# Performance work log

Hardware: AMD Instinct MI355X
Metric: run time of the kernel (lower is better)

Reference implementation:

```python
"""Hybrid diffusion / flow-matching trunk: DEPTH layers run for a context pass and a denoising step.

Each layer (the same weights serve both groups of requests):
  x += 1/2 * gate1 * SwiGLU_1(mod1(RMSNorm(x)))                  (macaron half-step 1)
  u  = mod2(RMSNorm(x)); z = u @ W_in                            (single combined input projection)
  branches on z: differential attention (4 heads), FNet 2-D DFT (4 channel groups),
                 bidirectional chunkwise mLSTM (4 heads)
  each branch -> D_MODEL, merged with per-channel sigmoid gates from u, then W_out
  x += gate2 * merged_out
  x += 1/2 * gate3 * SwiGLU_2(mod3(RMSNorm(x)))                  (macaron half-step 2)
Final RMSNorm. Modulation (shift, scale, gate) x3 = SiLU(cond) @ W_ada + b_ada, cond = c for latent
tokens and the learned vector c_ctx for context tokens.
Context tokens read only context tokens; latent tokens read cached context keys/values (one softmax
over context + latent keys) and seed each mLSTM direction from its cached final context state.

Inputs:
  x_prompt (BATCH, SEQ, D_MODEL)           context tokens of new requests
  x_sample (DEC_BATCH, DEC_SEQ, D_MODEL)   noisy latent tokens (grid rows = DEC_SEQ // GRID_W)
  cache_k  (DEC_BATCH, DEPTH, N_ATTN, PAST_LEN, 2*DH_ATTN)     context keys [k1|k2], no rotary
  cache_v  (DEC_BATCH, DEPTH, N_ATTN, PAST_LEN, 2*DH_ATTN)     context values
  state_C  (DEC_BATCH, DEPTH, 2, N_MLSTM, DH_MLSTM, DH_MLSTM)  final context mLSTM memory (fwd, bwd)
  state_n  (DEC_BATCH, DEPTH, 2, N_MLSTM, DH_MLSTM)            final context normaliser
  state_m  (DEC_BATCH, DEPTH, 2, N_MLSTM)                      final context stabiliser
  c        (DEC_BATCH, D_MODEL)            conditioning vectors of the denoising requests
  c_ctx    (D_MODEL,)                      learned context conditioning vector
  weights stacked with a leading DEPTH axis, plus g_final (D_MODEL,)
Output tuple:
  (y_prompt    (BATCH, SEQ, D_MODEL),
   y_sample    (DEC_BATCH, DEC_SEQ, D_MODEL),
   new_cache_k (BATCH, DEPTH, N_ATTN, SEQ, 2*DH_ATTN),
   new_cache_v (BATCH, DEPTH, N_ATTN, SEQ, 2*DH_ATTN),
   new_state_C (BATCH, DEPTH, 2, N_MLSTM, DH_MLSTM, DH_MLSTM),
   new_state_n (BATCH, DEPTH, 2, N_MLSTM, DH_MLSTM),
   new_state_m (BATCH, DEPTH, 2, N_MLSTM))
"""
import math
import jax
import jax.numpy as jnp
from jax import lax

D_MODEL = 1024
BATCH = 32
SEQ = 256
DEPTH = 2
DEC_BATCH = 4
DEC_SEQ = 1024
PAST_LEN = 256

GRID_W = 64
N_ATTN = 4
DH_ATTN = 64
W_ATTN = N_ATTN * 2 * DH_ATTN
N_FOUR = 4
DG_FOUR = 128
W_FOUR = N_FOUR * DG_FOUR
N_MLSTM = 4
DH_MLSTM = 128
W_MLSTM = N_MLSTM * DH_MLSTM
N_GATE = 4 * N_MLSTM
P_IN = 3 * W_ATTN + W_FOUR + 4 * W_MLSTM + N_GATE
SPLIT_AT = (W_ATTN, 2 * W_ATTN, 3 * W_ATTN, 3 * W_ATTN + W_FOUR,
            3 * W_ATTN + W_FOUR + W_MLSTM, 3 * W_ATTN + W_FOUR + 2 * W_MLSTM,
            3 * W_ATTN + W_FOUR + 3 * W_MLSTM, 3 * W_ATTN + W_FOUR + 4 * W_MLSTM)
N_BRANCH = 3
D_FF = 2816
N_MOD = 9
CHUNK = 64
Q_BLOCK = 128
ROPE_BASE = 10000.0
ROPE_AXIS_PAIRS = DH_ATTN // 4
ATTN_SCALE = DH_ATTN ** -0.5
MLSTM_K_SCALE = DH_MLSTM ** -0.5
EPS = 1e-6


def rms_norm(x, g):
    xf = x.astype(jnp.float32)
    y = xf * lax.rsqrt(jnp.mean(xf * xf, axis=-1, keepdims=True) + EPS)
    return (y * g.astype(jnp.float32)).astype(x.dtype)


def modulate(x, shift, scale):
    return x * (1 + scale[:, None, :]) + shift[:, None, :]


def adaln(cvec, w, b):
    m = jax.nn.silu(cvec) @ w + b
    return jnp.split(m, N_MOD, axis=-1)


def swiglu(u, w_in, w_out):
    a, g = jnp.split(u @ w_in, 2, axis=-1)
    return (jax.nn.silu(a) * g) @ w_out


def grid_rope(n_tok):
    rows = n_tok // GRID_W
    row = jnp.repeat(jnp.arange(rows, dtype=jnp.float32), GRID_W)
    col = (jnp.arange(n_tok) % GRID_W).astype(jnp.float32)
    inv = ROPE_BASE ** (-jnp.arange(ROPE_AXIS_PAIRS, dtype=jnp.float32) / ROPE_AXIS_PAIRS)
    ang = jnp.concatenate([row[:, None] * inv, col[:, None] * inv], axis=-1)
    return jnp.cos(ang), jnp.sin(ang)


def apply_rope(x, cos, sin):
    B, H, T, _ = x.shape
    xm = x.reshape(B, H, T, 2, DH_ATTN)
    c = cos[:, None, :].astype(x.dtype)
    s = sin[:, None, :].astype(x.dtype)
    half = DH_ATTN // 2
    x1, x2 = xm[..., :half], xm[..., half:]
    out = jnp.concatenate([x1 * c - x2 * s, x1 * s + x2 * c], axis=-1)
    return out.reshape(B, H, T, 2 * DH_ATTN)


def diff_lambda(lam_p, lam_init):
    lp = lam_p.astype(jnp.float32)
    return jnp.exp(jnp.sum(lp[0] * lp[1])) - jnp.exp(jnp.sum(lp[2] * lp[3])) + lam_init


def diff_attention(q, k, v, lam, lam_init, g_sub):
    B, H, Tq, _ = q.shape
    nb = Tq // Q_BLOCK
    k1, k2 = k[..., :DH_ATTN], k[..., DH_ATTN:]

    def block(qb):
        s1 = jnp.einsum('bhqd,bhkd->bhqk', qb[..., :DH_ATTN], k1).astype(jnp.float32) * ATTN_SCALE
        s2 = jnp.einsum('bhqd,bhkd->bhqk', qb[..., DH_ATTN:], k2).astype(jnp.float32) * ATTN_SCALE
        p = jax.nn.softmax(s1, axis=-1) - lam * jax.nn.softmax(s2, axis=-1)
        return jnp.einsum('bhqk,bhkd->bhqd', p.astype(v.dtype), v)

    qs = jnp.moveaxis(q.reshape(B, H, nb, Q_BLOCK, 2 * DH_ATTN), 2, 0)
    o = lax.map(block, qs)
    o = jnp.moveaxis(o, 0, 2).reshape(B, H, Tq, 2 * DH_ATTN)
    return rms_norm(o, g_sub) * (1.0 - lam_init)


def fourier_mix(z):
    B, T, _ = z.shape
    zg = z.reshape(B, T, N_FOUR, DG_FOUR).astype(jnp.float32)
    f = jnp.fft.fft2(zg, axes=(1, 3), norm='ortho').real
    return f.reshape(B, T, W_FOUR).astype(z.dtype)


def mlstm_scan(q, k, v, ig, lf, C0, n0, m0):
    B, H, T, D = q.shape
    nc = T // CHUNK

    def chunks(a):
        return jnp.moveaxis(a.reshape((B, H, nc, CHUNK) + a.shape[3:]), 2, 0)

    lower = jnp.tril(jnp.ones((CHUNK, CHUNK), dtype=bool))

    def step(carry, xs):
        C, n, m = carry
        qc, kc, vc, ic, fc = xs
        b = jnp.cumsum(fc, axis=-1)
        logw = jnp.where(lower, b[..., :, None] - b[..., None, :] + ic[..., None, :], -jnp.inf)
        prev = b + m[..., None]
        m_t = jnp.maximum(prev, jnp.max(logw, axis=-1))
        w = jnp.exp(logw - m_t[..., None])
        sp = jnp.exp(prev - m_t)
        s = jnp.einsum('bhtd,bhsd->bhts', qc, kc) * w
        num = sp[..., None] * jnp.einsum('bhvk,bhtk->bhtv', C, qc) + jnp.einsum('bhts,bhsv->bhtv', s, vc)
        den = sp * jnp.einsum('bhk,bhtk->bht', n, qc) + jnp.sum(s, axis=-1)
        h = num / jnp.maximum(jnp.abs(den), jnp.exp(-m_t))[..., None]
        m_new = m_t[..., -1]
        wl = jnp.exp(b[..., -1:] - b + ic - m_new[..., None])
        decay = jnp.exp(b[..., -1] + m - m_new)
        C_new = decay[..., None, None] * C + jnp.einsum('bhs,bhsv,bhsk->bhvk', wl, vc, kc)
        n_new = decay[..., None] * n + jnp.einsum('bhs,bhsk->bhk', wl, kc)
        return (C_new, n_new, m_new), h

    (C1, n1, m1), hs = lax.scan(step, (C0, n0, m0),
                                (chunks(q), chunks(k), chunks(v), chunks(ig), chunks(lf)))
    return jnp.moveaxis(hs, 0, 2).reshape(B, H, T, D), (C1, n1, m1)


def mlstm_bidirectional(q, k, v, ig_f, lf_f, ig_b, lf_b, C0, n0, m0):
    h_f, (Cf, nf, mf) = mlstm_scan(q, k, v, ig_f, lf_f, C0[:, 0], n0[:, 0], m0[:, 0])

    def rev(a):
        return jnp.flip(a, axis=2)

    h_b, (Cb, nb, mb) = mlstm_scan(rev(q), rev(k), rev(v), rev(ig_b), rev(lf_b),
                                   C0[:, 1], n0[:, 1], m0[:, 1])
    return h_f + rev(h_b), (jnp.stack([Cf, Cb], axis=1), jnp.stack([nf, nb], axis=1),
                            jnp.stack([mf, mb], axis=1))


def token_mixer(u, lp, lam_init, ctx):
    B, T, _ = u.shape
    z = u @ lp['w_in']
    za_q, za_k, za_v, zf, zm_q, zm_k, zm_v, zm_o, zg = jnp.split(z, SPLIT_AT, axis=-1)

    def attn_heads(a):
        return a.reshape(B, T, N_ATTN, 2 * DH_ATTN).transpose(0, 2, 1, 3)

    q, k, v = attn_heads(za_q), attn_heads(za_k), attn_heads(za_v)
    if ctx is None:
        q_use, k_use, v_use = q, k, v
    else:
        k_ctx, v_ctx, C0, n0, m0 = ctx
        cos, sin = grid_rope(T)
        q_use = apply_rope(q, cos, sin)
        k_use = jnp.concatenate([k_ctx.astype(k.dtype), apply_rope(k, cos, sin)], axis=2)
        v_use = jnp.concatenate([v_ctx.astype(v.dtype), v], axis=2)
    lam = diff_lambda(lp['attn_lambda'], lam_init)
    a_out = diff_attention(q_use, k_use, v_use, lam, lam_init, lp['g_attn_sub'])
    a_out = a_out.transpose(0, 2, 1, 3).reshape(B, T, W_ATTN)

    f_out = fourier_mix(zf)

    def mlstm_heads(a):
        return a.reshape(B, T, N_MLSTM, DH_MLSTM).transpose(0, 2, 1, 3).astype(jnp.float32)

    mq, mk, mv = mlstm_heads(zm_q), mlstm_heads(zm_k) * MLSTM_K_SCALE, mlstm_heads(zm_v)
    gates = (zg + lp['b_mgate']).astype(jnp.float32).reshape(B, T, 4, N_MLSTM).transpose(2, 0, 3, 1)
    ig_f, lf_f = gates[0], jax.nn.log_sigmoid(gates[1])
    ig_b, lf_b = gates[2], jax.nn.log_sigmoid(gates[3])
    if ctx is None:
        C0 = jnp.zeros((B, 2, N_MLSTM, DH_MLSTM, DH_MLSTM), jnp.float32)
        n0 = jnp.zeros((B, 2, N_MLSTM, DH_MLSTM), jnp.float32)
        m0 = jnp.zeros((B, 2, N_MLSTM), jnp.float32)
    h, (C1, n1, m1) = mlstm_bidirectional(mq, mk, mv, ig_f, lf_f, ig_b, lf_b,
                                          C0.astype(jnp.float32), n0.astype(jnp.float32),
                                          m0.astype(jnp.float32))
    h = rms_norm(h, lp['g_mlstm']).transpose(0, 2, 1, 3).reshape(B, T, W_MLSTM).astype(u.dtype)
    m_out = h * jax.nn.sigmoid(zm_o)

    gb = jax.nn.sigmoid(u @ lp['w_branch_gate']).reshape(B, T, N_BRANCH, D_MODEL)
    merged = (gb[:, :, 0] * (a_out @ lp['w_br_attn'])
              + gb[:, :, 1] * (f_out @ lp['w_br_four'])
              + gb[:, :, 2] * (m_out @ lp['w_br_mlstm']))
    out = merged @ lp['w_out']
    if ctx is None:
        dt = u.dtype
        return out, (k, v, C1.astype(dt), n1.astype(dt), m1.astype(dt))
    return out, None


def trunk_layer(x, mods, lp, lam_init, ctx):
    sh1, sc1, gt1, sh2, sc2, gt2, sh3, sc3, gt3 = mods
    g = lp['g_norm']
    u = modulate(rms_norm(x, g[0]), sh1, sc1)
    x = x + 0.5 * gt1[:, None, :] * swiglu(u, lp['w_ffn1_in'], lp['w_ffn1_out'])
    u = modulate(rms_norm(x, g[1]), sh2, sc2)
    y, ctx_out = token_mixer(u, lp, lam_init, ctx)
    x = x + gt2[:, None, :] * y
    u = modulate(rms_norm(x, g[2]), sh3, sc3)
    x = x + 0.5 * gt3[:, None, :] * swiglu(u, lp['w_ffn2_in'], lp['w_ffn2_out'])
    return x, ctx_out


def setup_inputs(seed: int = 0) -> dict:
    key = jax.random.key(seed)
    ks = jax.random.split(key, 32)
    D = D_MODEL

    def nrm(k, shape, scale):
        return scale * jax.random.normal(k, shape, jnp.float32)

    is_forget = jnp.array([False, True, False, True])
    b_in_gate = nrm(ks[16], (DEPTH, 4, N_MLSTM), 0.1)
    b_fg_gate = 3.0 + 3.0 * jax.random.uniform(ks[17], (DEPTH, 4, N_MLSTM), jnp.float32)
    b_mgate = jnp.where(is_forget[None, :, None], b_fg_gate, b_in_gate).reshape(DEPTH, N_GATE)
    return {
        'x_prompt': nrm(ks[0], (BATCH, SEQ, D), 1.0),
        'x_sample': nrm(ks[1], (DEC_BATCH, DEC_SEQ, D), 1.0),
        'cache_k': nrm(ks[2], (DEC_BATCH, DEPTH, N_ATTN, PAST_LEN, 2 * DH_ATTN), 1.0),
        'cache_v': nrm(ks[3], (DEC_BATCH, DEPTH, N_ATTN, PAST_LEN, 2 * DH_ATTN), 1.0),
        'state_C': nrm(ks[4], (DEC_BATCH, DEPTH, 2, N_MLSTM, DH_MLSTM, DH_MLSTM), 0.3),
        'state_n': nrm(ks[5], (DEC_BATCH, DEPTH, 2, N_MLSTM, DH_MLSTM), 0.3),
        'state_m': nrm(ks[6], (DEC_BATCH, DEPTH, 2, N_MLSTM), 1.0),
        'c': nrm(ks[7], (DEC_BATCH, D), 1.0),
        'c_ctx': nrm(ks[8], (D,), 1.0),
        'w_ada': nrm(ks[9], (DEPTH, D, N_MOD * D), 0.5 * D ** -0.5),
        'b_ada': nrm(ks[10], (DEPTH, N_MOD * D), 0.02),
        'g_norm': 1.0 + nrm(ks[11], (DEPTH, 3, D), 0.02),
        'w_ffn1_in': nrm(ks[12], (DEPTH, D, 2 * D_FF), D ** -0.5),
        'w_ffn1_out': nrm(ks[13], (DEPTH, D_FF, D), D_FF ** -0.5),
        'w_ffn2_in': nrm(ks[14], (DEPTH, D, 2 * D_FF), D ** -0.5),
        'w_ffn2_out': nrm(ks[15], (DEPTH, D_FF, D), D_FF ** -0.5),
        'w_in': nrm(ks[18], (DEPTH, D, P_IN), D ** -0.5),
        'b_mgate': b_mgate,
        'attn_lambda': nrm(ks[19], (DEPTH, 4, DH_ATTN), 0.1),
        'g_attn_sub': 1.0 + nrm(ks[20], (DEPTH, 2 * DH_ATTN), 0.02),
        'g_mlstm': 1.0 + nrm(ks[21], (DEPTH, DH_MLSTM), 0.02),
        'w_branch_gate': nrm(ks[22], (DEPTH, D, N_BRANCH * D), D ** -0.5),
        'w_br_attn': nrm(ks[23], (DEPTH, W_ATTN, D), W_ATTN ** -0.5),
        'w_br_four': nrm(ks[24], (DEPTH, W_FOUR, D), W_FOUR ** -0.5),
        'w_br_mlstm': nrm(ks[25], (DEPTH, W_MLSTM, D), W_MLSTM ** -0.5),
        'w_out': nrm(ks[26], (DEPTH, D, D), D ** -0.5),
        'g_final': 1.0 + nrm(ks[27], (D,), 0.02),
    }


def reference(x_prompt, x_sample, cache_k, cache_v, state_C, state_n, state_m, c, c_ctx,
              w_ada, b_ada, g_norm, w_ffn1_in, w_ffn1_out, w_ffn2_in, w_ffn2_out, w_in, b_mgate,
              attn_lambda, g_attn_sub, g_mlstm, w_branch_gate, w_br_attn, w_br_four, w_br_mlstm,
              w_out, g_final):
    hp = x_prompt
    hs = x_sample
    ks_l, vs_l, Cs_l, ns_l, ms_l = [], [], [], [], []
    for l in range(DEPTH):
        lam_init = 0.8 - 0.6 * math.exp(-0.3 * l)
        lp = {
            'g_norm': g_norm[l], 'w_ffn1_in': w_ffn1_in[l], 'w_ffn1_out': w_ffn1_out[l],
            'w_ffn2_in': w_ffn2_in[l], 'w_ffn2_out': w_ffn2_out[l], 'w_in': w_in[l],
            'b_mgate': b_mgate[l], 'attn_lambda': attn_lambda[l], 'g_attn_sub': g_attn_sub[l],
            'g_mlstm': g_mlstm[l], 'w_branch_gate': w_branch_gate[l], 'w_br_attn': w_br_attn[l],
            'w_br_four': w_br_four[l], 'w_br_mlstm': w_br_mlstm[l], 'w_out': w_out[l],
        }
        mods_ctx = adaln(c_ctx[None, :], w_ada[l], b_ada[l])
        mods_lat = adaln(c, w_ada[l], b_ada[l])
        hp, (k_l, v_l, C_l, n_l, m_l) = trunk_layer(hp, mods_ctx, lp, lam_init, None)
        ctx_l = (cache_k[:, l], cache_v[:, l], state_C[:, l], state_n[:, l], state_m[:, l])
        hs, _ = trunk_layer(hs, mods_lat, lp, lam_init, ctx_l)
        ks_l.append(k_l)
        vs_l.append(v_l)
        Cs_l.append(C_l)
        ns_l.append(n_l)
        ms_l.append(m_l)
    y_prompt = rms_norm(hp, g_final)
    y_sample = rms_norm(hs, g_final)
    new_cache_k = jnp.stack(ks_l, axis=1)
    new_cache_v = jnp.stack(vs_l, axis=1)
    new_state_C = jnp.stack(Cs_l, axis=1)
    new_state_n = jnp.stack(ns_l, axis=1)
    new_state_m = jnp.stack(ms_l, axis=1)
    return (y_prompt, y_sample, new_cache_k, new_cache_v, new_state_C, new_state_n, new_state_m)
```

## Files before the change

### kernel.hip

```cpp
#include <hip/hip_runtime.h>
#include <hip/hip_cooperative_groups.h>
#include <cstdio>
namespace cg = cooperative_groups;

typedef unsigned short u16;
typedef short bf16x8 __attribute__((ext_vector_type(8)));
typedef short bf16x4 __attribute__((ext_vector_type(4)));
typedef float f32x4 __attribute__((ext_vector_type(4)));
#define LAS __attribute__((address_space(3)))

constexpr int D = 1024, NTOK = 12288, NCTX = 8192, DFF = 2816, PIN = 4112, NBIG = 7936, ZLD = 3584, GBLD = 3072;
constexpr int LDS_BYTES = 131072;
#ifndef PROBE
#define PROBE 0
#endif
constexpr float EPS = 1e-6f;
constexpr size_t O_Y = 0, O_CK = 12582912, O_CV = 20971520, O_SC = 29360128, O_SN = 37748736, O_SM = 37814272;

struct Params {
  const float *x_prompt, *x_sample, *cache_k, *cache_v, *state_C, *state_n, *state_m, *c, *c_ctx, *w_ada, *b_ada, *g_norm,
      *w_ffn1_in, *w_ffn1_out, *w_ffn2_in, *w_ffn2_out, *w_in, *b_mgate, *attn_lambda, *g_attn_sub, *g_mlstm, *w_branch_gate,
      *w_br_attn, *w_br_four, *w_br_mlstm, *w_out, *g_final;
  float* out;
  u16 *wt_ffn1_in, *wt_ffn1_out, *wt_ffn2_in, *wt_ffn2_out, *wt_big, *wt_br, *wt_out;
  u16 *u, *zA, *gb, *Yt, *brin, *hdir, *cs1024, *cs256;
  float *mods, *gate, *rope, *lam, *part;
  unsigned* ctr;
};

typedef float f32x2_ __attribute__((ext_vector_type(2)));
typedef __bf16 bf16v2_ __attribute__((ext_vector_type(2)));
__device__ __forceinline__ unsigned cvt_pk_bf16(float lo, float hi) { f32x2_ v = {lo, hi}; bf16v2_ r = __builtin_convertvector(v, bf16v2_); return __builtin_bit_cast(unsigned, r); }
__device__ __forceinline__ u16 f2bf(float f) { return (u16)cvt_pk_bf16(f, 0.f); }
typedef unsigned u32x4 __attribute__((ext_vector_type(4)));
typedef unsigned u32x2 __attribute__((ext_vector_type(2)));
__device__ __forceinline__ float bf2f(u16 h) { return __uint_as_float(((unsigned)h) << 16); }
__device__ __forceinline__ int tid_opaque() { int t = threadIdx.x; asm volatile("" : "+v"(t)); return t; }
__device__ __forceinline__ float sigmoidf_(float x) { return __builtin_amdgcn_rcpf(1.f + __builtin_amdgcn_exp2f(-1.4426950408889634f * x)); }
__device__ __forceinline__ int cond_of(int row) { return row < NCTX ? 0 : 1 + ((row - NCTX) >> 10); }
__device__ __forceinline__ float lam_init_of(int l) { return l == 0 ? 0.2f : (0.8f - 0.6f * 0.74081822068f); }


#define XB_TMO      128
#define XB_XCNT(j)  (256  + 64 * (j))
#define XB_XSUB(j)  (1280 + 64 * (j))
#define XB_XGEN(j)  (2304 + 64 * (j))
#define XB_TOP      3328
#define XB_TOPGEN   3392
#define XCD_BAR_WORDS 3456
#define XB_CTR      3520
#define XB_PCNT     3584
#define XB_MCNT     3904
#define BAR_TOTAL_WORDS 4352
#define XB_SPIN_CAP (1u << 18)
__device__ __forceinline__ unsigned xb_ld(unsigned* p)              { return __hip_atomic_load(p, __ATOMIC_RELAXED, __HIP_MEMORY_SCOPE_AGENT); }
__device__ __forceinline__ unsigned xb_add(unsigned* p, unsigned v) { return __hip_atomic_fetch_add(p, v, __ATOMIC_RELAXED, __HIP_MEMORY_SCOPE_AGENT); }
__device__ __forceinline__ unsigned xb_xcc_id() { return (unsigned)__builtin_amdgcn_s_getreg((3 << 11) | 20) & 0xFu; }
#define XB_SPIN(cond, bar) do { unsigned _sp = 0; while (cond) { __builtin_amdgcn_s_sleep(1); \
    if ((++_sp & 255u) == 0u) { if (xb_ld(&(bar)[XB_TMO])) break; if (_sp > XB_SPIN_CAP) { atomicAdd(&(bar)[XB_TMO], 1u); break; } } } } while (0)
struct XcdBarrier { unsigned* bar; unsigned x; volatile LAS unsigned* st; };
__device__ __forceinline__ XcdBarrier xcd_barrier_post(unsigned* bar, volatile LAS unsigned* st) {
  XcdBarrier b; b.bar = bar; b.x = xb_xcc_id(); b.st = st;
  if (threadIdx.x == 0) (void)xb_add(&bar[XB_XCNT(b.x)], 1u);
  return b;
}
__device__ __forceinline__ void xcd_barrier_complete(unsigned* bar, unsigned x, unsigned& nloc, unsigned& nx) {
  const unsigned G = gridDim.x * gridDim.y * gridDim.z;
  unsigned sum, cnt, mine, sp = 0u;
  for (;;) {
    sum = 0u; cnt = 0u; mine = 0u;
#pragma unroll
    for (unsigned j = 0; j < 16; ++j) { const unsigned c = xb_ld(&bar[XB_XCNT(j)]); sum += c; cnt += (c > 0u) ? 1u : 0u; mine = (j == x) ? c : mine; }
    if (sum == G) break;
    __builtin_amdgcn_s_sleep(1);
    if ((++sp & 255u) == 0u) { if (xb_ld(&bar[XB_TMO])) break; if (sp > XB_SPIN_CAP) { atomicAdd(&bar[XB_TMO], 1u); break; } }
  }
  nloc = mine > 0u ? mine : 1u; nx = cnt > 0u ? cnt : 1u;
}
__device__ __forceinline__ void xcd_barrier(const XcdBarrier& b) {
  asm volatile("s_waitcnt vmcnt(0)" ::: "memory");
  __syncthreads();
  if (threadIdx.x == 0) {
    unsigned* bar = b.bar;
    __builtin_amdgcn_s_waitcnt(0);
    unsigned nloc = b.st[0], nx = b.st[1];
    if (nloc == 0u) { xcd_barrier_complete(bar, b.x, nloc, nx); b.st[0] = nloc; b.st[1] = nx; }
    const unsigned old = xb_add(&bar[XB_XSUB(b.x)], 1u);
    const unsigned gen = old / nloc;
    if (old + 1u == (gen + 1u) * nloc) {
      __builtin_amdgcn_fence(__ATOMIC_RELEASE, "agent");
      asm volatile("s_waitcnt vmcnt(0)" ::: "memory");
      const unsigned og = xb_add(&bar[XB_TOP], 1u);
      const unsigned tg = og / nx;
      if (og + 1u == (tg + 1u) * nx) xb_add(&bar[XB_TOPGEN], 1u);
      else XB_SPIN(xb_ld(&bar[XB_TOPGEN]) == tg, bar);
      __builtin_amdgcn_fence(__ATOMIC_ACQUIRE, "agent");
      xb_add(&bar[XB_XGEN(b.x)], 1u);
      asm volatile("s_waitcnt vmcnt(0)" ::: "memory");
    } else {
      XB_SPIN(xb_ld(&bar[XB_XGEN(b.x)]) == gen, bar);
      __builtin_amdgcn_fence(__ATOMIC_ACQUIRE, "agent");
      asm volatile("s_waitcnt vmcnt(0)" ::: "memory");
    }
  }
  __syncthreads();
}

constexpr int BM = 256, BK = 64, HALF = 128, HTB = HALF * BK * 2;
__device__ __forceinline__ int lds_byte(int r, int c) { const int st = (r >> 4) * 2 + (c >> 5), rr = r & 15, cc = c & 31, ob = rr * 64 + cc * 2; return st * 1024 + (ob ^ (((ob >> 9) & 1) << 5)); }
__device__ __forceinline__ void stage_rc(int b, int& R, int& C) { const int st = b / 1024, sb = b % 1024, swz = sb ^ (((sb >> 9) & 1) << 5); R = (st >> 1) * 16 + swz / 64; C = (st & 1) * 32 + (swz % 64) / 2; }
__device__ __forceinline__ int perm32(int rho) { const int n = rho >> 4, i = rho & 15; return 8 * (i >> 2) + 4 * n + (i & 3); }

struct GUnit { const char* A; const char* B; int pm, pn, aux; };

__device__ __forceinline__ bool tile_order(int L, int nM, int nN, int& pm, int& pn) {
  const int nwg = nM * nN; if (L >= nwg) return false;
  int wgid = L; { const int q = nwg / 8, r = nwg % 8, xcd = wgid % 8, off = wgid / 8; wgid = (xcd < r ? xcd * (q + 1) : r * (q + 1) + (xcd - r) * q) + off; }
  const int nig = 8 * nN, gid = wgid / nig, fm = gid * 8, gsz = (nM - fm) < 8 ? (nM - fm) : 8;
  pm = fm + ((wgid % nig) % gsz); pn = (wgid % nig) / gsz; return true;
}

template <class Sched, class Epi>
__device__ __forceinline__ void gemm_phase(LAS unsigned char* lds, const int lda, const int ldb, const int K, const Sched& S, const Epi& E) {
  const int tid = tid_opaque(), wid = __builtin_amdgcn_readfirstlane(tid >> 6), lane = tid & 63, wr = wid >> 2, wc = wid & 3, fr = lane & 15, fq = lane >> 4;
  const int nt = K / BK;
  unsigned voffA[2], voffB[2];
#pragma unroll
  for (int i = 0; i < 2; ++i) { int R, C; stage_rc(tid * 16 + i * 8192, R, C); const int Rb = (R & ~31) + perm32(R & 31);
    voffA[i] = (unsigned)(R * lda + C) * 2u; voffB[i] = (unsigned)(Rb * ldb + C) * 2u; }
  const size_t kstep = (size_t)(BK * 2);
  const size_t hstepA = (size_t)HALF * lda * 2, hstepB = (size_t)HALF * ldb * 2;
  const unsigned ldsw = (unsigned)wid * 1024u;
  const int aoff = lds_byte(wr * 64 + fr, fq * 8), boff = lds_byte(wc * 32 + fr, fq * 8);
#define PG8_SA(b, h) (((b) * 2 + (h)) * HTB)
#define PG8_SB(b, h) ((4 + (b) * 2 + (h)) * HTB)
#define PG8_STAGE(bufoff, gbase, voff) do { _Pragma("unroll") for (int _i = 0; _i < 2; ++_i) \
    __builtin_amdgcn_global_load_lds((const unsigned*)((const char*)(gbase) + (voff)[_i]), (LAS unsigned*)(lds + (bufoff) + ldsw + _i * 8192), 16, 0, 0); } while (0)
#define PG8_LDA(dst, b, h) do { _Pragma("unroll") for (int m = 0; m < 4; ++m) _Pragma("unroll") for (int k = 0; k < 2; ++k) dst[m][k] = *(const LAS bf16x8*)(lds + PG8_SA(b, h) + aoff + m * 2048 + k * 1024); } while (0)
#define PG8_LDB(dst, b, h) do { _Pragma("unroll") for (int n = 0; n < 2; ++n) _Pragma("unroll") for (int k = 0; k < 2; ++k) dst[n][k] = *(const LAS bf16x8*)(lds + PG8_SB(b, h) + boff + n * 2048 + k * 1024); } while (0)
#define PG8_MMA(ai, bj, At, Bt) do { __builtin_amdgcn_s_setprio(1); _Pragma("unroll") for (int m = 0; m < 4; ++m) _Pragma("unroll") for (int n = 0; n < 2; ++n) _Pragma("unroll") for (int k = 0; k < 2; ++k) \
    acc[ai][bj][m][n] = __builtin_amdgcn_mfma_f32_16x16x32_bf16(Bt[n][k], At[m][k], acc[ai][bj][m][n], 0, 0, 0); __builtin_amdgcn_s_setprio(0); } while (0)
#define PG8_WAIT_V(n) asm volatile("s_waitcnt vmcnt(" #n ")" ::: "memory")
#define PG8_WAIT_L(n) asm volatile("s_waitcnt lgkmcnt(" #n ")" ::: "memory")
#define PG8_BAR __builtin_amdgcn_s_barrier()
#define PG8_SCHED __builtin_amdgcn_sched_barrier(0)
  GUnit cur, nxt; int ui = 0;
  if (!S.next(0, cur)) return;
  f32x4 acc[2][2][4][2];
#pragma unroll
  for (int a = 0; a < 2; ++a)
#pragma unroll
    for (int b = 0; b < 2; ++b)
#pragma unroll
      for (int m = 0; m < 4; ++m)
#pragma unroll
        for (int n = 0; n < 2; ++n) acc[a][b][m][n] = (f32x4){0.f, 0.f, 0.f, 0.f};
  bf16x8 At[4][2], B0[2][2], B1[2][2];
  const char* cA = cur.A; const char* cB = cur.B;
  PG8_STAGE(PG8_SB(0, 0), cB, voffB); PG8_STAGE(PG8_SA(0, 0), cA, voffA); PG8_STAGE(PG8_SB(0, 1), cB + hstepB, voffB); PG8_STAGE(PG8_SA(0, 1), cA + hstepA, voffA);
  if (wr == 1) PG8_BAR;
  PG8_WAIT_V(4); PG8_BAR;
  PG8_STAGE(PG8_SB(1, 0), cB + kstep, voffB); PG8_STAGE(PG8_SA(1, 0), cA + kstep, voffA); PG8_STAGE(PG8_SB(1, 1), cB + hstepB + kstep, voffB);
  PG8_WAIT_V(6); PG8_BAR;
  for (;;) {
    const bool has_next = S.next(ui + 1, nxt);
    const char* nA = has_next ? nxt.A : cA; const char* nB = has_next ? nxt.B : cB;
    for (int t = 0; t < nt; t += 2) {
      const bool last = (t == nt - 2);
      const char* a1 = cA + (size_t)(t + 1) * kstep;
      const char* a2 = last ? nA : cA + (size_t)(t + 2) * kstep; const char* b2 = last ? nB : cB + (size_t)(t + 2) * kstep;
      const char* a3 = a2 + kstep; const char* b3 = b2 + kstep;
      PG8_LDB(B0, 0, 0); PG8_SCHED; PG8_LDA(At, 0, 0); PG8_STAGE(PG8_SA(1, 1), a1 + hstepA, voffA);
      PG8_WAIT_L(8); PG8_BAR; PG8_WAIT_L(0); PG8_MMA(0, 0, At, B0); PG8_BAR; PG8_SCHED;
      PG8_LDB(B1, 0, 1); PG8_STAGE(PG8_SB(0, 0), b2, voffB);
      PG8_BAR; PG8_WAIT_L(0); PG8_MMA(0, 1, At, B1); PG8_BAR;
      PG8_LDA(At, 0, 1); PG8_STAGE(PG8_SA(0, 0), a2, voffA);
      PG8_BAR; PG8_WAIT_L(0); PG8_MMA(1, 0, At, B0); PG8_BAR; PG8_SCHED;
      PG8_STAGE(PG8_SB(0, 1), b2 + hstepB, voffB);
      PG8_WAIT_V(6); PG8_BAR; PG8_MMA(1, 1, At, B1); PG8_BAR;
      PG8_LDB(B0, 1, 0); PG8_SCHED; PG8_LDA(At, 1, 0); PG8_STAGE(PG8_SA(0, 1), a2 + hstepA, voffA);
      PG8_WAIT_L(8); PG8_BAR; PG8_WAIT_L(0); PG8_MMA(0, 0, At, B0); PG8_BAR; PG8_SCHED;
      PG8_LDB(B1, 1, 1); PG8_STAGE(PG8_SB(1, 0), b3, voffB);
      PG8_BAR; PG8_WAIT_L(0); PG8_MMA(0, 1, At, B1); PG8_BAR;
      PG8_LDA(At, 1, 1); PG8_STAGE(PG8_SA(1, 0), a3, voffA);
      PG8_BAR; PG8_WAIT_L(0); PG8_MMA(1, 0, At, B0); PG8_BAR; PG8_SCHED;
      PG8_STAGE(PG8_SB(1, 1), b3 + hstepB, voffB);
      PG8_WAIT_V(6); PG8_BAR; PG8_MMA(1, 1, At, B1); PG8_BAR;
    }
    if constexpr (!Epi::AFTER_DRAIN) E(acc, cur, wr, wc, fr, fq);
    if (!has_next) break;
#pragma unroll
    for (int a = 0; a < 2; ++a)
#pragma unroll
      for (int b = 0; b < 2; ++b)
#pragma unroll
        for (int m = 0; m < 4; ++m)
#pragma unroll
          for (int n = 0; n < 2; ++n) acc[a][b][m][n] = (f32x4){0.f, 0.f, 0.f, 0.f};
    cur = nxt; cA = nA; cB = nB; ++ui;
  }
  PG8_WAIT_V(0);
  if (wr == 0) PG8_BAR;
  PG8_BAR;
  if constexpr (Epi::AFTER_DRAIN) E.fused(acc, cur, wr, wc, fr, fq, lds);
#undef PG8_SA
#undef PG8_SB
#undef PG8_STAGE
#undef PG8_LDA
#undef PG8_LDB
#undef PG8_MMA
#undef PG8_WAIT_V
#undef PG8_WAIT_L
#undef PG8_BAR
#undef PG8_SCHED
}

struct TileSched {
  const u16* A; const u16* B; int lda, ldb, nM, nN, G, c;
  __device__ __forceinline__ bool next(int i, GUnit& u) const {
    int pm, pn; if (!tile_order(i * G + c, nM, nN, pm, pn)) return false;
    u.pm = pm; u.pn = pn; u.aux = 0; u.A = (const char*)(A + (size_t)pm * BM * lda); u.B = (const char*)(B + (size_t)pn * BM * ldb); return true;
  }
};
struct BranchSched {
  const u16* brin; const u16* wbr; int G, c;
  __device__ __forceinline__ bool next(int i, GUnit& u) const {
    int pm, pn; const int ti = i / 3, br = i - ti * 3; if (!tile_order(ti * G + c, 48, 4, pm, pn)) return false;
    u.pm = pm; u.pn = pn; u.aux = br; u.A = (const char*)(brin + (size_t)br * NTOK * 512 + (size_t)pm * BM * 512); u.B = (const char*)(wbr + (size_t)br * D * 512 + (size_t)pn * BM * 512); return true;
  }
};
struct OneSched { GUnit u; __device__ __forceinline__ bool next(int i, GUnit& o) const { if (i != 0) return false; o = u; return true; } };

__device__ __forceinline__ bf16x8 pack8(const f32x4& a, const f32x4& b) {
  u32x4 o; o[0] = cvt_pk_bf16(a[0], a[1]); o[1] = cvt_pk_bf16(a[2], a[3]); o[2] = cvt_pk_bf16(b[0], b[1]); o[3] = cvt_pk_bf16(b[2], b[3]); return __builtin_bit_cast(bf16x8, o);
}
__device__ __forceinline__ bf16x4 pack4(float a, float b, float c, float d) { u32x2 o; o[0] = cvt_pk_bf16(a, b); o[1] = cvt_pk_bf16(c, d); return __builtin_bit_cast(bf16x4, o); }

struct EpiSwiglu {
  static constexpr bool AFTER_DRAIN = false;
  u16* h;
  __device__ __forceinline__ void operator()(const f32x4 (&acc)[2][2][4][2], const GUnit& u, int wr, int wc, int fr, int fq) const {
    const int row0 = u.pm * BM + wr * 64 + fr, col0 = u.pn * 128 + wc * 32 + fq * 8;
#pragma unroll
    for (int ai = 0; ai < 2; ++ai)
#pragma unroll
      for (int m = 0; m < 4; ++m) {
        f32x4 r[2];
#pragma unroll
        for (int n = 0; n < 2; ++n)
#pragma unroll
          for (int j = 0; j < 4; ++j) { const float a = acc[ai][0][m][n][j], g = acc[ai][1][m][n][j]; r[n][j] = a * sigmoidf_(a) * g; }
        *(bf16x8*)(h + (size_t)(row0 + ai * HALF + m * 16) * DFF + col0) = pack8(r[0], r[1]);
      }
  }
};
struct EpiResidNorm {
  static constexpr bool AFTER_DRAIN = true;
  const Params& p; int l, kind;
  __device__ __forceinline__ void fused(f32x4 (&acc)[2][2][4][2], const GUnit& un, int wr, int wc, int fr, int fq, LAS unsigned char* lds) const {
    const bool isout = kind == 8, fin = (kind == 11 && l == 1), firstres = (l == 0 && kind == 2);
    const int use = l * 3 + (kind == 2 ? 0 : (isout ? 1 : 2)), nk = kind == 2 ? 1 : (isout ? 2 : 0), nl = kind == 11 ? l + 1 : l;
    float* x = p.out; const float* xc = firstres ? p.x_prompt : p.out; const float* xl = firstres ? p.x_sample : p.out + (size_t)NCTX * D;
    const float* gatev = p.mods + (size_t)l * 5 * 9216 + (isout ? 5 : (kind == 2 ? 2 : 8)) * 1024; const float coef = isout ? 1.0f : 0.5f;
    u16* u = p.u; const float* gn = fin ? p.g_final : p.g_norm + ((size_t)nl * 3 + nk) * D; const float* mdn = fin ? p.mods : p.mods + (size_t)nl * 5 * 9216 + nk * 3 * 1024;
    float* part = p.part + (size_t)use * 48 * 4 * 256; unsigned* cnt = p.ctr + XB_PCNT + use * 48;
    const int tid = tid_opaque();
    const int row0 = un.pm * BM + wr * 64 + fr, col0 = un.pn * BM + wc * 32 + fq * 8;
    const int cond = cond_of(un.pm * BM);
    const float* gp = gatev + cond * 9216 + col0;
    const float* xs = (un.pm < 32) ? xc : xl - (size_t)NCTX * D;
    LAS float* rp = (LAS float*)lds; LAS float* rs = rp + 1024;
    f32x4 g[2][2];
#pragma unroll
    for (int bj = 0; bj < 2; ++bj)
#pragma unroll
      for (int n = 0; n < 2; ++n) g[bj][n] = coef * *(const f32x4*)(gp + bj * HALF + n * 4);
#pragma unroll
    for (int ai = 0; ai < 2; ++ai)
#pragma unroll
      for (int m = 0; m < 4; ++m) {
        f32x4 xv[2][2];
#pragma unroll
        for (int bj = 0; bj < 2; ++bj)
#pragma unroll
          for (int n = 0; n < 2; ++n) xv[bj][n] = *(const f32x4*)(xs + (size_t)(row0 + ai * HALF + m * 16) * D + col0 + bj * HALF + n * 4);
        float s = 0.f;
#pragma unroll
        for (int bj = 0; bj < 2; ++bj)
#pragma unroll
          for (int n = 0; n < 2; ++n) { const f32x4 xn = xv[bj][n] + g[bj][n] * acc[ai][bj][m][n]; acc[ai][bj][m][n] = xn;
            s += xn[0] * xn[0] + xn[1] * xn[1] + xn[2] * xn[2] + xn[3] * xn[3];
            if (!fin) *(f32x4*)(x + (size_t)(row0 + ai * HALF + m * 16) * D + col0 + bj * HALF + n * 4) = xn; }
        s += __shfl_xor(s, 16); s += __shfl_xor(s, 32);
        if (fq == 0) rp[(ai * HALF + wr * 64 + m * 16 + fr) * 4 + wc] = s;
      }
    __syncthreads();
    float* slot = part + (size_t)(un.pm * 4) * 256;
    if (tid < 256) { const float t = (rp[tid * 4] + rp[tid * 4 + 1]) + (rp[tid * 4 + 2] + rp[tid * 4 + 3]);
      __hip_atomic_store(slot + un.pn * 256 + tid, t, __ATOMIC_RELAXED, __HIP_MEMORY_SCOPE_AGENT); }
    asm volatile("s_waitcnt vmcnt(0)" ::: "memory");
    __syncthreads();
    if (tid == 0) {
      __hip_atomic_fetch_add(cnt + un.pm, 1u, __ATOMIC_RELAXED, __HIP_MEMORY_SCOPE_AGENT);
      unsigned sp = 0;
      while (__hip_atomic_load(cnt + un.pm, __ATOMIC_RELAXED, __HIP_MEMORY_SCOPE_AGENT) < 4u) { __builtin_amdgcn_s_sleep(1); if (++sp > (1u << 22)) break; }
    }
    __syncthreads();
    if (tid < 256) { float t = 0.f;
#pragma unroll
      for (int q = 0; q < 4; ++q) t += __hip_atomic_load(slot + q * 256 + tid, __ATOMIC_RELAXED, __HIP_MEMORY_SCOPE_AGENT);
      rs[tid] = rsqrtf(t * (1.f / 1024.f) + EPS); }
    __syncthreads();
    const float* md = mdn + cond * 9216 + col0; const float* gnp = gn + col0;
    f32x4 gw[2][2], sh[2][2];
#pragma unroll
    for (int bj = 0; bj < 2; ++bj)
#pragma unroll
      for (int n = 0; n < 2; ++n) { gw[bj][n] = *(const f32x4*)(gnp + bj * HALF + n * 4);
        if (!fin) { gw[bj][n] *= (1.f + *(const f32x4*)(md + 1024 + bj * HALF + n * 4)); sh[bj][n] = *(const f32x4*)(md + bj * HALF + n * 4); } }
#pragma unroll
    for (int ai = 0; ai < 2; ++ai)
#pragma unroll
      for (int m = 0; m < 4; ++m) { const int rl = ai * HALF + wr * 64 + m * 16 + fr; const float rstd = rs[rl]; const unsigned eo = (unsigned)((un.pm * BM + rl) * D + col0);
#pragma unroll
        for (int bj = 0; bj < 2; ++bj) {
          if (fin) { *(f32x4*)(x + (eo + bj * HALF)) = acc[ai][bj][m][0] * rstd * gw[bj][0]; *(f32x4*)(x + (eo + bj * HALF + 4)) = acc[ai][bj][m][1] * rstd * gw[bj][1]; }
          else *(bf16x8*)(u + (eo + bj * HALF)) = pack8(acc[ai][bj][m][0] * rstd * gw[bj][0] + sh[bj][0], acc[ai][bj][m][1] * rstd * gw[bj][1] + sh[bj][1]); } }
  }
};
struct EpiBig {
  static constexpr bool AFTER_DRAIN = false;
  u16 *zA, *gb, *Yt; float* out; int l; float* gate; const float* bmg;
  __device__ __forceinline__ void operator()(const f32x4 (&acc)[2][2][4][2], const GUnit& u, int wr, int wc, int fr, int fq) const {
    const int row0 = u.pm * BM + wr * 64 + fr; const int pn = u.pn; const int colw = wc * 32 + fq * 8;
#pragma unroll
    for (int ai = 0; ai < 2; ++ai)
#pragma unroll
      for (int m = 0; m < 4; ++m) {
        const int row = row0 + ai * HALF + m * 16;
#pragma unroll
        for (int bj = 0; bj < 2; ++bj) {
          const int c = pn * BM + bj * HALF + colw;
          f32x4 v0 = acc[ai][bj][m][0], v1 = acc[ai][bj][m][1];
          if (pn < 6) {
            *(bf16x8*)(zA + (size_t)row * ZLD + c) = pack8(v0, v1);
            if (pn >= 2 && row < NCTX) {
              const int cc = (c - 512) & 511, hh = cc >> 7, d = cc & 127, b = row >> 8, t = row & 255;
              float* o = out + (pn < 4 ? O_CK : O_CV) + ((((size_t)(b * 2 + l) * 4 + hh) * 256 + t) * 128 + d);
              *(f32x4*)o = v0; *(f32x4*)(o + 4) = v1;
            }
          } else if (pn < 10) {
            const int cp = c - 1536, g = cp >> 8, j = cp & 255, cs = j >> 7, np = j & 127;
            u16* base;
            if (row < NCTX) { const int b = row >> 8, t = row & 255; base = Yt + (size_t)b * 512 * 512 + (size_t)(g * 128 + np) * 512 + cs * 256 + t;
#pragma unroll
              for (int q = 0; q < 4; ++q) { base[(size_t)q * 512] = f2bf(v0[q]); base[(size_t)(q + 4) * 512] = f2bf(v1[q]); }
            } else { const int rr = row - NCTX, b = rr >> 10, t = rr & 1023; base = Yt + (size_t)32 * 512 * 512 + (size_t)b * 512 * 2048 + (size_t)(g * 128 + np) * 2048 + cs * 1024 + t;
#pragma unroll
              for (int q = 0; q < 4; ++q) { base[(size_t)q * 2048] = f2bf(v0[q]); base[(size_t)(q + 4) * 2048] = f2bf(v1[q]); }
            }
          } else if (pn < 18) {
            if (pn == 12 || pn == 13) { v0 *= 0.08838834764831845f; v1 *= 0.08838834764831845f; }
            if (pn >= 16) {
#pragma unroll
              for (int q = 0; q < 4; ++q) { v0[q] = sigmoidf_(v0[q]); v1[q] = sigmoidf_(v1[q]); }
            }
            *(bf16x8*)(zA + (size_t)row * ZLD + (c - 1024)) = pack8(v0, v1);
          } else if (pn < 30) {
#pragma unroll
            for (int q = 0; q < 4; ++q) { v0[q] = sigmoidf_(v0[q]); v1[q] = sigmoidf_(v1[q]); }
            *(bf16x8*)(gb + (size_t)row * GBLD + (c - 4608)) = pack8(v0, v1);
          } else if (bj == 0 && wc == 0 && fq < 2) {
#pragma unroll
            for (int q = 0; q < 8; ++q) { const int j = fq * 8 + q; float a = (q < 4 ? v0[q] : v1[q - 4]) + bmg[l * 16 + j];
              if ((j >> 2) & 1) a = fminf(a, 0.f) - log1pf(__expf(-fabsf(a)));
              gate[(size_t)row * 16 + j] = a; }
          }
        }
      }
  }
};
struct EpiBranch {
  static constexpr bool AFTER_DRAIN = false;
  u16* tmp; const u16* gb; u16* merged;
  __device__ __forceinline__ void operator()(const f32x4 (&acc)[2][2][4][2], const GUnit& u, int wr, int wc, int fr, int fq) const {
    const int row0 = u.pm * BM + wr * 64 + fr, col0 = u.pn * BM + wc * 32 + fq * 8; const int br = u.aux;
    u16* dst = br < 2 ? tmp : merged;
#pragma unroll
    for (int ai = 0; ai < 2; ++ai)
#pragma unroll
      for (int mp = 0; mp < 2; ++mp) {
        bf16x8 g8[2][2], t8[2][2];
#pragma unroll
        for (int mm = 0; mm < 2; ++mm)
#pragma unroll
          for (int bj = 0; bj < 2; ++bj) { const int row = row0 + ai * HALF + (mp * 2 + mm) * 16, c = col0 + bj * HALF;
            g8[mm][bj] = *(const bf16x8*)(gb + (size_t)row * GBLD + br * D + c);
            if (br > 0) t8[mm][bj] = *(const bf16x8*)(tmp + (size_t)row * D + c); }
#pragma unroll
        for (int mm = 0; mm < 2; ++mm)
#pragma unroll
          for (int bj = 0; bj < 2; ++bj) { const int row = row0 + ai * HALF + (mp * 2 + mm) * 16, c = col0 + bj * HALF; const int m = mp * 2 + mm;
            f32x4 r0, r1;
#pragma unroll
            for (int q = 0; q < 4; ++q) { r0[q] = bf2f((u16)g8[mm][bj][q]) * acc[ai][bj][m][0][q]; r1[q] = bf2f((u16)g8[mm][bj][q + 4]) * acc[ai][bj][m][1][q]; }
            if (br > 0) {
#pragma unroll
              for (int q = 0; q < 4; ++q) { r0[q] += bf2f((u16)t8[mm][bj][q]); r1[q] += bf2f((u16)t8[mm][bj][q + 4]); } }
            *(bf16x8*)(dst + (size_t)row * D + c) = pack8(r0, r1); }
      }
  }
};
struct EpiFour {
  static constexpr bool AFTER_DRAIN = false;
  u16* fo; float scale;
  __device__ __forceinline__ void operator()(const f32x4 (&acc)[2][2][4][2], const GUnit& u, int wr, int wc, int fr, int fq) const {
    const int row0 = u.pm + wr * 64 + fr, col0 = u.pn * BM + wc * 32 + fq * 8;
#pragma unroll
    for (int ai = 0; ai < 2; ++ai)
#pragma unroll
      for (int m = 0; m < 4; ++m)
#pragma unroll
        for (int bj = 0; bj < 2; ++bj)
          *(bf16x8*)(fo + (size_t)(row0 + ai * HALF + m * 16) * 512 + col0 + bj * HALF) = pack8(acc[ai][bj][m][0] * scale, acc[ai][bj][m][1] * scale);
  }
};

struct TrJob { const float* src; u16* dst; int lds_, ldd, k0, ns0, nd0, mode; };
__device__ __forceinline__ void tr_decode(const Params& p, int l, int j, TrJob& t) {
  t.mode = 0;
  if (j < 352 || (j >= 528 && j < 880)) { const bool second = j >= 528; const int q = second ? j - 528 : j; const int kt = q / 22, nb = q % 22;
    t.src = (second ? p.w_ffn2_in : p.w_ffn1_in) + (size_t)l * D * 2 * DFF; t.dst = second ? p.wt_ffn2_in : p.wt_ffn1_in; t.lds_ = 2 * DFF; t.ldd = D; t.k0 = kt * 64; t.ns0 = nb * 256; t.nd0 = 0; t.mode = 1; }
  else if (j < 528 || (j >= 880 && j < 1056)) { const bool second = j >= 880; const int q = second ? j - 880 : j - 352; const int kt = q >> 2, nb = q & 3;
    t.src = (second ? p.w_ffn2_out : p.w_ffn1_out) + (size_t)l * DFF * D; t.dst = second ? p.wt_ffn2_out : p.wt_ffn1_out; t.lds_ = D; t.ldd = DFF; t.k0 = kt * 64; t.ns0 = nb * 256; t.nd0 = t.ns0; }
  else if (j < 1280) { const int q = j - 1056, kt = q / 14, nb = q % 14; t.src = p.w_in + (size_t)l * D * PIN; t.dst = p.wt_big; t.lds_ = PIN; t.ldd = D; t.k0 = kt * 64;
    if (nb < 6) { t.ns0 = nb * 256; t.nd0 = t.ns0; } else { t.ns0 = 2048 + (nb - 6) * 256; t.nd0 = t.ns0 + 512; } }
  else if (j < 1472) { const int q = j - 1280, kt = q / 12, nb = q % 12; t.src = p.w_branch_gate + (size_t)l * D * 3 * D; t.dst = p.wt_big; t.lds_ = 3 * D; t.ldd = D; t.k0 = kt * 64; t.ns0 = nb * 256; t.nd0 = 4608 + t.ns0; }
  else if (j < 1568) { const int q = j - 1472, br = q >> 5, jj = q & 31, kt = jj >> 2, nb = jj & 3;
    t.src = (br == 0 ? p.w_br_attn : br == 1 ? p.w_br_four : p.w_br_mlstm) + (size_t)l * 512 * D; t.dst = p.wt_br + (size_t)br * D * 512; t.lds_ = D; t.ldd = 512; t.k0 = kt * 64; t.ns0 = nb * 256; t.nd0 = t.ns0; }
  else { const int q = j - 1568, kt = q >> 2, nb = q & 3; t.src = p.w_out + (size_t)l * D * D; t.dst = p.wt_out; t.lds_ = D; t.ldd = D; t.k0 = kt * 64; t.ns0 = nb * 256; t.nd0 = t.ns0; }
}
__device__ __forceinline__ void tr_load(const TrJob& t, int tid, f32x4 (&r)[8]) {
#pragma unroll
  for (int i = 0; i < 8; ++i) { const int idx = tid + i * 512, kk = idx >> 6, c4 = idx & 63; r[i] = *(const f32x4*)(t.src + (size_t)(t.k0 + kk) * t.lds_ + t.ns0 + c4 * 4); }
}

__device__ void wf_job(const Params& p, int l, int job, LAS float* sm) {
  const int tid = tid_opaque();
  const int g = job >> 5, kb = (job >> 1) & 15, jh = job & 1; LAS float* W = sm; LAS float* ct = sm + 64 * 129;
  __syncthreads();
  for (int i = tid; i < 64 * 32; i += 512) { const int kk = i >> 5, c4 = i & 31;
    const float4 v = *(const float4*)(p.w_in + ((size_t)l * D + kb * 64 + kk) * PIN + 1536 + g * 128 + c4 * 4);
    LAS float* s = W + kk * 129 + c4 * 4; s[0] = v.x; s[1] = v.y; s[2] = v.z; s[3] = v.w; }
  if (tid < 128) ct[tid] = cospif((float)tid / 64.f);
  __syncthreads();
  const int kk = tid & 63, jg = tid >> 6; float a[16];
#pragma unroll
  for (int q = 0; q < 16; ++q) a[q] = 0.f;
  const int jbase = jh * 128 + jg * 16;
  for (int c = 0; c < 128; ++c) { const float w = W[kk * 129 + c];
#pragma unroll
    for (int q = 0; q < 16; ++q) { const int j = jbase + q; const int idx = jh ? ((c * (j - 128) - 32) & 127) : ((c * j) & 127); a[q] += w * ct[idx]; } }
#pragma unroll
  for (int q = 0; q < 16; ++q) p.wt_big[(size_t)(1536 + g * 256 + jbase + q) * D + kb * 64 + kk] = f2bf(a[q]);
}

__device__ void mods_job(const Params& p, int job, LAS float* sm) {
  const int tid = tid_opaque();
  const int l = job / 72, cb = job % 72; LAS float* sc = sm; LAS float* part = sm + 5 * 1024;
  __syncthreads();
  for (int i = tid; i < 5 * 1024; i += 512) { const int ci = i >> 10, k = i & 1023; const float v = ci == 0 ? p.c_ctx[k] : p.c[(ci - 1) * D + k]; sc[i] = v * sigmoidf_(v); }
  __syncthreads();
  const int cg4 = tid & 31, kp = tid >> 5; f32x4 a[5];
#pragma unroll
  for (int ci = 0; ci < 5; ++ci) a[ci] = (f32x4){0.f, 0.f, 0.f, 0.f};
  const float* wp = p.w_ada + ((size_t)l * D + kp * 64) * 9216 + cb * 128 + cg4 * 4;
#pragma unroll 8
  for (int k = 0; k < 64; ++k) { const f32x4 w = *(const f32x4*)(wp + (size_t)k * 9216);
#pragma unroll
    for (int ci = 0; ci < 5; ++ci) a[ci] += sc[ci * 1024 + kp * 64 + k] * w; }
#pragma unroll
  for (int ci = 0; ci < 5; ++ci)
#pragma unroll
    for (int q = 0; q < 4; ++q) part[(kp * 5 + ci) * 128 + cg4 * 4 + q] = a[ci][q];
  __syncthreads();
  for (int o = tid; o < 640; o += 512) { const int ci = o >> 7, cc = o & 127; float s = p.b_ada[(size_t)l * 9216 + cb * 128 + cc];
    for (int q = 0; q < 16; ++q) s += part[(q * 5 + ci) * 128 + cc];
    p.mods[((size_t)l * 5 + ci) * 9216 + cb * 128 + cc] = s; }
}

__device__ void prep_seg(const Params& p, int l, int seg, LAS unsigned char* lds, volatile LAS int* segdone) {
  if (segdone[l * 2 + seg]) return;
  const int tid = tid_opaque(); LAS float* sm = (LAS float*)lds; LAS int* s_job = (LAS int*)(lds + 131072 - 16);
  const int qi = 8 + l * 2 + seg;
  const int npre = seg ? 129 : (l == 0 ? 144 : 0), trofs = seg ? 528 : 0, ntr = seg ? 1104 : 528;
  const int trbase = npre, njobs = npre + ntr;
  int job;
  for (;;) {
    __syncthreads();
    if (tid == 0) *s_job = (int)atomicAdd(p.ctr + XB_CTR + qi, 1u);
    __syncthreads();
    job = *s_job;
    if (job >= njobs && tid == 0) segdone[l * 2 + seg] = 1;
    if (job >= trbase) break;
    if (seg && job == 128) { for (int i = tid; i < 16 * 1024; i += 512) { const int j = i >> 10, k = i & 1023; p.wt_big[(size_t)(7680 + j) * D + k] = f2bf(p.w_in[((size_t)l * D + k) * PIN + 4096 + j]); } }
    else if (seg) wf_job(p, l, job, sm); else mods_job(p, job, sm);
  }
  if (job >= njobs) return;
  f32x4 r[8]; TrJob t;
  tr_decode(p, l, job - trbase + trofs, t); tr_load(t, tid, r);
  for (;;) {
    __syncthreads();
#pragma unroll
    for (int i = 0; i < 8; ++i) { const int idx = tid + i * 512, kk = idx >> 6, c4 = idx & 63; LAS float* s = sm + kk * 257 + c4 * 4; s[0] = r[i][0]; s[1] = r[i][1]; s[2] = r[i][2]; s[3] = r[i][3]; }
    if (tid == 0) *s_job = (int)atomicAdd(p.ctr + XB_CTR + qi, 1u);
    __syncthreads();
    const int nextjob = *s_job; const TrJob cur = t;
    if (nextjob >= njobs && tid == 0) segdone[l * 2 + seg] = 1;
    if (nextjob < njobs) { tr_decode(p, l, nextjob - trbase + trofs, t); tr_load(t, tid, r); }
#pragma unroll
    for (int i = 0; i < 4; ++i) { const int unit = tid + i * 512, nn = unit >> 3, ch = unit & 7; bf16x8 o;
#pragma unroll
      for (int q = 0; q < 8; ++q) o[q] = (short)f2bf(sm[(ch * 8 + q) * 257 + nn]);
      int drow;
      if (cur.mode == 1) { const int col = cur.ns0 + nn, isg = col >= DFF, hid = col - isg * DFF; drow = (hid >> 7) * 256 + isg * 128 + (hid & 127); } else drow = cur.nd0 + nn;
      *(bf16x8*)(cur.dst + (size_t)drow * cur.ldd + cur.k0 + ch * 8) = o; }
    if (nextjob >= njobs) break;
  }
}

__device__ void phase0(const Params& p, LAS unsigned char* lds) {
  const int tid = tid_opaque(); const int G = gridDim.x;
  if (blockIdx.x == 0 && tid >= 64 && tid < 66) { const int l = tid - 64; const float* lp = p.attn_lambda + l * 256; float s1 = 0.f, s2 = 0.f;
    for (int i = 0; i < 64; ++i) { s1 += lp[i] * lp[64 + i]; s2 += lp[128 + i] * lp[192 + i]; }
    p.lam[l] = expf(s1) - expf(s2) + lam_init_of(l); }
  const int gtid = blockIdx.x * 512 + tid, gn = G * 512;
  for (int i = gtid; i < 1024 * 2048; i += gn) { const int tp = i >> 11, col = i & 2047, t = col & 1023, s = col >> 10; const int r = (t * tp) & 1023; const float x = (float)r / 512.f;
    p.cs1024[i] = f2bf(s ? -sinpif(x) : cospif(x)); }
  for (int i = gtid; i < 256 * 512; i += gn) { const int tp = i >> 9, col = i & 511, t = col & 255, s = col >> 8; const int r = (t * tp) & 255; const float x = (float)r / 128.f;
    p.cs256[i] = f2bf(s ? -sinpif(x) : cospif(x)); }
  for (int i = gtid; i < 1024 * 32; i += gn) { const int t = i >> 5, pp = i & 31; const float pos = pp < 16 ? (float)(t >> 6) : (float)(t & 63);
    const float inv = powf(10000.f, -(float)(pp & 15) / 16.f); float s, c; sincosf(pos * inv, &s, &c); p.rope[2 * i] = c; p.rope[2 * i + 1] = s; }
}

__device__ __forceinline__ float wave_sum(float v) {
#pragma unroll
  for (int o = 32; o >= 1; o >>= 1) v += __shfl_xor(v, o);
  return v;
}
__device__ void norm_phase(const Params& p, int l, int which, LAS unsigned char* lds) {
  const int tid = tid_opaque(), wid = tid >> 6, lane = tid & 63; const bool gates = which == 1;
  LAS float* Wg = (LAS float*)lds; LAS float* ur = Wg + 16384 + wid * 1024;
  if (gates) { __syncthreads();
    for (int i = tid; i < 4096; i += 512) { const int k = i >> 2, q = i & 3; const float4 v = *(const float4*)(p.w_in + ((size_t)l * D + k) * PIN + 4096 + q * 4);
      LAS float* s = Wg + k * 16 + q * 4; s[0] = v.x; s[1] = v.y; s[2] = v.z; s[3] = v.w; }
    __syncthreads(); }
  float* X = p.out; const bool first = (l == 0 && which == 0);
  const float* Xc = first ? p.x_prompt : X; const float* Xl = first ? p.x_sample : X + (size_t)NCTX * D;
#define XROW(r) ((r) < NCTX ? Xc + (size_t)(r) * D : Xl + (size_t)((r) - NCTX) * D)
  f32x4 v[4], vn[4];
  { const int rg0 = blockIdx.x; if (rg0 < NTOK / 8) { const float* xr = XROW(rg0 * 8 + wid);
#pragma unroll
      for (int i = 0; i < 4; ++i) v[i] = *(const f32x4*)(xr + i * 256 + lane * 4); } }
  for (int rg = blockIdx.x; rg < NTOK / 8; rg += gridDim.x) {
    const int row = rg * 8 + wid; float* xr = X + (size_t)row * D;
    const int rgn = rg + gridDim.x;
    if (rgn < NTOK / 8) { const float* xn = XROW(rgn * 8 + wid);
#pragma unroll
      for (int i = 0; i < 4; ++i) vn[i] = *(const f32x4*)(xn + i * 256 + lane * 4); }
    float ss = 0.f;
#pragma unroll
    for (int i = 0; i < 4; ++i) ss += v[i][0] * v[i][0] + v[i][1] * v[i][1] + v[i][2] * v[i][2] + v[i][3] * v[i][3];
    ss = wave_sum(ss); const float rstd = rsqrtf(ss * (1.f / 1024.f) + EPS);
    if (which == 3) {
#pragma unroll
      for (int i = 0; i < 4; ++i) { const f32x4 g = *(const f32x4*)(p.g_final + i * 256 + lane * 4); *(f32x4*)(xr + i * 256 + lane * 4) = v[i] * rstd * g; }
    } else {
      const float* md = p.mods + ((size_t)l * 5 + cond_of(row)) * 9216 + which * 3 * 1024; const float* gn = p.g_norm + ((size_t)l * 3 + which) * D;
#pragma unroll
      for (int i = 0; i < 4; ++i) { const int c = i * 256 + lane * 4; const f32x4 g = *(const f32x4*)(gn + c), sh = *(const f32x4*)(md + c), sc = *(const f32x4*)(md + 1024 + c);
        v[i] = v[i] * rstd * g * (1.f + sc) + sh;
        *(bf16x4*)(p.u + (size_t)row * D + c) = pack4(v[i][0], v[i][1], v[i][2], v[i][3]); }
      if (gates) {
        __syncthreads();
#pragma unroll
        for (int i = 0; i < 4; ++i) { LAS float* s = ur + i * 256 + lane * 4; s[0] = v[i][0]; s[1] = v[i][1]; s[2] = v[i][2]; s[3] = v[i][3]; }
        __syncthreads();
        const int j = lane & 15, kp = lane >> 4; float a = 0.f;
#pragma unroll 8
        for (int kk = 0; kk < 256; ++kk) a += ur[kk * 4 + kp] * Wg[(kk * 4 + kp) * 16 + j];
        a += __shfl_xor(a, 16); a += __shfl_xor(a, 32);
        if (lane < 16) { a += p.b_mgate[l * 16 + j]; if ((j >> 2) & 1) a = fminf(a, 0.f) - log1pf(__expf(-fabsf(a))); p.gate[(size_t)row * 16 + j] = a; }
      }
    }
#pragma unroll
    for (int i = 0; i < 4; ++i) v[i] = vn[i];
  }
}

__device__ void attn_item(const Params& p, int l, int item, LAS unsigned char* lds) {
  const int tid = tid_opaque(), wid = tid >> 6, lane = tid & 63, fr = lane & 15, fq = lane >> 4;
  const bool lat = item < 128; int b, h, qb, seqbase, nkt;
  if (lat) { b = item >> 5; h = (item >> 3) & 3; qb = item & 7; seqbase = NCTX + b * 1024; nkt = 20; }
  else { const int i2 = item - 128; b = i2 >> 3; h = (i2 >> 1) & 3; qb = i2 & 1; seqbase = b * 256; nkt = 4; }
  LAS unsigned char* Ks = lds; LAS unsigned char* VT = lds + 64 * 272;
  const float2* rope = (const float2*)p.rope;
  const int qtok = qb * 128 + wid * 16 + fr;
  bf16x8 Qf[2][2];
  { const u16* qp = p.zA + (size_t)(seqbase + qtok) * ZLD + h * 128;
#pragma unroll
    for (int i = 0; i < 2; ++i)
#pragma unroll
      for (int kk = 0; kk < 2; ++kk) Qf[i][kk] = *(const bf16x8*)(qp + i * 64 + kk * 32 + fq * 8);
    if (lat) {
#pragma unroll
      for (int j = 0; j < 8; ++j) { const float2 cs = rope[qtok * 32 + fq * 8 + j];
#pragma unroll
        for (int i = 0; i < 2; ++i) { const float x1 = bf2f((u16)Qf[i][0][j]), x2 = bf2f((u16)Qf[i][1][j]);
          Qf[i][0][j] = (short)f2bf(x1 * cs.x - x2 * cs.y); Qf[i][1][j] = (short)f2bf(x1 * cs.y + x2 * cs.x); } }
    }
  }
  f32x4 O[2][8];
#pragma unroll
  for (int i = 0; i < 2; ++i)
#pragma unroll
    for (int d = 0; d < 8; ++d) O[i][d] = (f32x4){0.f, 0.f, 0.f, 0.f};
  float mrun[2] = {-1e30f, -1e30f}, lrun[2] = {0.f, 0.f};
  const float sc = 0.125f * 1.4426950408889634f;
  const int skey = tid >> 3, ssub = tid & 7, smap = ssub >> 2, spg = ssub & 3, sd1 = smap * 64 + spg * 8;
  f32x4 kraw[4], vraw[4]; float2 rcs[8];
#define ATT_ISSUE(kt_) do { const int kt__ = (kt_); const int gk = kt__ * 64 + skey, gkv = kt__ * 64 + lane; \
    if (lat && kt__ < 4) { const float* kp = p.cache_k + ((((size_t)(b * 2 + l) * 4 + h) * 256 + gk) * 128) + sd1; \
      kraw[0] = *(const f32x4*)kp; kraw[1] = *(const f32x4*)(kp + 4); kraw[2] = *(const f32x4*)(kp + 32); kraw[3] = *(const f32x4*)(kp + 36); \
      const float* vp = p.cache_v + ((((size_t)(b * 2 + l) * 4 + h) * 256 + gkv) * 128) + wid * 16; \
      vraw[0] = *(const f32x4*)vp; vraw[1] = *(const f32x4*)(vp + 4); vraw[2] = *(const f32x4*)(vp + 8); vraw[3] = *(const f32x4*)(vp + 12); \
    } else { const int tok = lat ? gk - 256 : gk, tokv = lat ? gkv - 256 : gkv; const u16* kp = p.zA + (size_t)(seqbase + tok) * ZLD + 512 + h * 128 + sd1; \
      kraw[0] = *(const f32x4*)kp; kraw[1] = *(const f32x4*)(kp + 32); \
      const u16* vp = p.zA + (size_t)(seqbase + tokv) * ZLD + 1024 + h * 128 + wid * 16; vraw[0] = *(const f32x4*)vp; vraw[1] = *(const f32x4*)(vp + 8); \
      if (lat) { _Pragma("unroll") for (int j = 0; j < 8; ++j) rcs[j] = rope[tok * 32 + spg * 8 + j]; } } } while (0)
  ATT_ISSUE(0);
  for (int kt = 0; kt < nkt; ++kt) {
    __syncthreads();
    { float x1[8], x2[8];
      if (lat && kt < 4) {
#pragma unroll
        for (int j = 0; j < 4; ++j) { x1[j] = kraw[0][j]; x1[j + 4] = kraw[1][j]; x2[j] = kraw[2][j]; x2[j + 4] = kraw[3][j]; }
      } else { const bf16x8 a = __builtin_bit_cast(bf16x8, kraw[0]), bb = __builtin_bit_cast(bf16x8, kraw[1]);
#pragma unroll
        for (int j = 0; j < 8; ++j) { x1[j] = bf2f((u16)a[j]); x2[j] = bf2f((u16)bb[j]); }
        if (lat) {
#pragma unroll
          for (int j = 0; j < 8; ++j) { const float2 cs = rcs[j]; const float o1 = x1[j] * cs.x - x2[j] * cs.y, o2 = x1[j] * cs.y + x2[j] * cs.x; x1[j] = o1; x2[j] = o2; }
        }
      }
      bf16x8 o1, o2;
      { u32x4 t1, t2;
#pragma unroll
        for (int j = 0; j < 4; ++j) { t1[j] = cvt_pk_bf16(x1[2 * j], x1[2 * j + 1]); t2[j] = cvt_pk_bf16(x2[2 * j], x2[2 * j + 1]); }
        o1 = __builtin_bit_cast(bf16x8, t1); o2 = __builtin_bit_cast(bf16x8, t2); }
      *(LAS bf16x8*)(Ks + skey * 272 + sd1 * 2) = o1; *(LAS bf16x8*)(Ks + skey * 272 + (sd1 + 32) * 2) = o2;
    }
    { const int key = lane, d0 = wid * 16; u16 xv[16];
      if (lat && kt < 4) {
#pragma unroll
        for (int q = 0; q < 4; ++q)
#pragma unroll
          for (int j = 0; j < 4; ++j) xv[q * 4 + j] = f2bf(vraw[q][j]);
      } else { const bf16x8 a = __builtin_bit_cast(bf16x8, vraw[0]), bb = __builtin_bit_cast(bf16x8, vraw[1]);
#pragma unroll
        for (int j = 0; j < 8; ++j) { xv[j] = (u16)a[j]; xv[j + 8] = (u16)bb[j]; } }
      const int pos = (key & 32) | (((key >> 2) & 3) << 3) | (((key >> 4) & 1) << 2) | (key & 3);
#pragma unroll
      for (int i = 0; i < 16; ++i) *(LAS u16*)(VT + (d0 + i) * 144 + pos * 2) = xv[i];
    }
    if (kt + 1 < nkt) ATT_ISSUE(kt + 1);
    __syncthreads();
    bf16x8 Pf[2][2];
#pragma unroll
    for (int i = 0; i < 2; ++i) {
      f32x4 S[4];
#pragma unroll
      for (int st = 0; st < 4; ++st) { S[st] = (f32x4){0.f, 0.f, 0.f, 0.f};
#pragma unroll
        for (int kk = 0; kk < 2; ++kk) { const bf16x8 Kf = *(const LAS bf16x8*)(Ks + (st * 16 + fr) * 272 + (i * 64 + kk * 32 + fq * 8) * 2);
          S[st] = __builtin_amdgcn_mfma_f32_16x16x32_bf16(Kf, Qf[i][kk], S[st], 0, 0, 0); } }
      float mx = -1e30f;
#pragma unroll
      for (int st = 0; st < 4; ++st)
#pragma unroll
        for (int j = 0; j < 4; ++j) mx = fmaxf(mx, S[st][j]);
      mx = fmaxf(mx, __shfl_xor(mx, 16)); mx = fmaxf(mx, __shfl_xor(mx, 32));
      const float mnew = fmaxf(mrun[i], mx), alpha = __builtin_amdgcn_exp2f((mrun[i] - mnew) * sc); mrun[i] = mnew;
      float ls = 0.f;
#pragma unroll
      for (int st = 0; st < 4; ++st)
#pragma unroll
        for (int j = 0; j < 4; ++j) { const float pv = __builtin_amdgcn_exp2f((S[st][j] - mnew) * sc); ls += pv; S[st][j] = pv; }
      lrun[i] = lrun[i] * alpha + ls;
#pragma unroll
      for (int d = 0; d < 8; ++d) O[i][d] *= alpha;
#pragma unroll
      for (int ks = 0; ks < 2; ++ks)
#pragma unroll
        for (int j = 0; j < 1; ++j) Pf[i][ks] = pack8(S[2 * ks], S[2 * ks + 1]);
    }
#pragma unroll
    for (int d = 0; d < 8; ++d)
#pragma unroll
      for (int ks = 0; ks < 2; ++ks) { const bf16x8 Vf = *(const LAS bf16x8*)(VT + (d * 16 + fr) * 144 + (ks * 32 + fq * 8) * 2);
        O[0][d] = __builtin_amdgcn_mfma_f32_16x16x32_bf16(Vf, Pf[0][ks], O[0][d], 0, 0, 0);
        O[1][d] = __builtin_amdgcn_mfma_f32_16x16x32_bf16(Vf, Pf[1][ks], O[1][d], 0, 0, 0); }
  }
#undef ATT_ISSUE
  float inv[2];
#pragma unroll
  for (int i = 0; i < 2; ++i) { float lt = lrun[i]; lt += __shfl_xor(lt, 16); lt += __shfl_xor(lt, 32); inv[i] = 1.f / lt; }
  const float lam = p.lam[l], li = lam_init_of(l); const float i0 = inv[0], i1 = inv[1] * lam;
  float ss = 0.f;
#pragma unroll
  for (int d = 0; d < 8; ++d)
#pragma unroll
    for (int j = 0; j < 4; ++j) { const float o = O[0][d][j] * i0 - O[1][d][j] * i1; O[0][d][j] = o; ss += o * o; }
  ss += __shfl_xor(ss, 16); ss += __shfl_xor(ss, 32);
  const float rstd = rsqrtf(ss * (1.f / 128.f) + EPS) * (1.f - li);
  u16* op = p.brin + (size_t)(seqbase + qtok) * 512 + h * 128 + fq * 4; const float* gs = p.g_attn_sub + l * 128 + fq * 4;
#pragma unroll
  for (int d = 0; d < 8; ++d) { const f32x4 g = *(const f32x4*)(gs + d * 16);
    *(bf16x4*)(op + d * 16) = pack4(O[0][d][0] * rstd * g[0], O[0][d][1] * rstd * g[1], O[0][d][2] * rstd * g[2], O[0][d][3] * rstd * g[3]); }
}

__device__ void mlstm_item(const Params& p, int l, int item, LAS unsigned char* lds) {
  const int tid = tid_opaque(), wid = tid >> 6, lane = tid & 63, fr = lane & 15, fq = lane >> 4;
  const bool lat = item < 32; int b, h, dir, seqbase, T;
  if (lat) { b = item >> 3; h = (item >> 1) & 3; dir = item & 1; seqbase = NCTX + b * 1024; T = 1024; }
  else { const int i2 = item - 32; b = i2 >> 3; h = (i2 >> 1) & 3; dir = i2 & 1; seqbase = b * 256; T = 256; }
  const int nch = T >> 6;
  LAS unsigned char* Qs = lds; LAS unsigned char* Ks = lds + 17408; LAS unsigned char* KTs = lds + 34816; LAS unsigned char* VTs = lds + 53248;
  LAS unsigned char* Cs = lds + 71680; LAS unsigned char* Ss = lds + 106496; LAS float* fl = (LAS float*)(lds + 115712);
  LAS float* a_s = fl; LAS float* g_s = fl + 64; LAS float* sp_s = fl + 128; LAS float* wl_s = fl + 192; LAS float* em_s = fl + 256; LAS float* nq_s = fl + 320;
  LAS float* denp = fl + 384; LAS float* nvec = fl + 512; LAS float* scal = fl + 640;
  const size_t sidx = ((size_t)(b * 2 + l) * 2 + dir) * 4 + h;
  f32x4 accC[8];
  __syncthreads();
  if (lat) { const float* cp = p.state_C + sidx * 16384 + (size_t)(wid * 16 + fr) * 128 + fq * 4;
#pragma unroll
    for (int kt = 0; kt < 8; ++kt) accC[kt] = *(const f32x4*)(cp + kt * 16);
    if (tid < 128) nvec[tid] = p.state_n[sidx * 128 + tid];
  } else {
#pragma unroll
    for (int kt = 0; kt < 8; ++kt) accC[kt] = (f32x4){0.f, 0.f, 0.f, 0.f};
    if (tid < 128) nvec[tid] = 0.f;
  }
#pragma unroll
  for (int kt = 0; kt < 8; ++kt) *(LAS bf16x4*)(Cs + (wid * 16 + fr) * 272 + (kt * 16 + fq * 4) * 2) = pack4(accC[kt][0], accC[kt][1], accC[kt][2], accC[kt][3]);
  float mst = lat ? p.state_m[sidx] : 0.f;
  f32x4 qraw[2], kraw[2], vraw[2]; float igr = 0.f, lfr = 0.f;
#define ML_ISSUE(ch_) do { const int ch__ = (ch_); { const int pos = tid >> 3, c16 = (tid & 7) * 16; const int gp_ = ch__ * 64 + pos, tok = dir ? T - 1 - gp_ : gp_; \
      const u16* zp = p.zA + (size_t)(seqbase + tok) * ZLD + h * 128 + c16; \
      qraw[0] = *(const f32x4*)(zp + 1536); qraw[1] = *(const f32x4*)(zp + 1536 + 8); kraw[0] = *(const f32x4*)(zp + 2048); kraw[1] = *(const f32x4*)(zp + 2048 + 8); } \
    { const int gp_ = ch__ * 64 + lane, tok = dir ? T - 1 - gp_ : gp_; const u16* vp = p.zA + (size_t)(seqbase + tok) * ZLD + 2560 + h * 128 + wid * 16; \
      vraw[0] = *(const f32x4*)vp; vraw[1] = *(const f32x4*)(vp + 8); \
      if (wid == 0) { const float* gp = p.gate + (size_t)(seqbase + tok) * 16 + dir * 8 + h; igr = gp[0]; lfr = gp[4]; } } } while (0)
  ML_ISSUE(0);
  for (int ch = 0; ch < nch; ++ch) {
    if (wid == 0) {
      const float ig = igr, lf = lfr; float bs = lf;
#pragma unroll
      for (int o = 1; o < 64; o <<= 1) { const float t = __shfl_up(bs, o); if (lane >= o) bs += t; }
      const float a = ig - bs; float gm = a;
#pragma unroll
      for (int o = 1; o < 64; o <<= 1) { const float t = __shfl_up(gm, o); if (lane >= o) gm = fmaxf(gm, t); }
      gm = fmaxf(gm, mst);
      const float g63 = __shfl(gm, 63), b63 = __shfl(bs, 63);
      a_s[lane] = a; g_s[lane] = gm; sp_s[lane] = __expf(mst - gm); wl_s[lane] = __expf(a - g63); em_s[lane] = __expf(-(bs + gm));
      if (lane == 0) { scal[0] = __expf(mst - g63); scal[1] = b63 + g63; } }
    { const int pos = tid >> 3, c16 = (tid & 7) * 16;
      *(LAS f32x4*)(Qs + pos * 272 + c16 * 2) = qraw[0]; *(LAS f32x4*)(Qs + pos * 272 + c16 * 2 + 16) = qraw[1];
      *(LAS f32x4*)(Ks + pos * 272 + c16 * 2) = kraw[0]; *(LAS f32x4*)(Ks + pos * 272 + c16 * 2 + 16) = kraw[1]; }
    { const bf16x8 v0 = __builtin_bit_cast(bf16x8, vraw[0]), v1 = __builtin_bit_cast(bf16x8, vraw[1]);
#pragma unroll
      for (int i = 0; i < 8; ++i) { *(LAS u16*)(VTs + (wid * 16 + i) * 144 + lane * 2) = (u16)v0[i]; *(LAS u16*)(VTs + (wid * 16 + 8 + i) * 144 + lane * 2) = (u16)v1[i]; } }
    if (ch + 1 < nch) ML_ISSUE(ch + 1);
    __syncthreads();
    { const float wl = wl_s[lane]; const bf16x8 k0 = *(const LAS bf16x8*)(Ks + lane * 272 + wid * 32), k1 = *(const LAS bf16x8*)(Ks + lane * 272 + wid * 32 + 16);
#pragma unroll
      for (int i = 0; i < 8; ++i) { *(LAS u16*)(KTs + (wid * 16 + i) * 144 + lane * 2) = f2bf(bf2f((u16)k0[i]) * wl); *(LAS u16*)(KTs + (wid * 16 + 8 + i) * 144 + lane * 2) = f2bf(bf2f((u16)k1[i]) * wl); } }
    { const int tt = wid & 3, spq = wid >> 2; const int t = tt * 16 + fr; const float gt = g_s[t]; float dsum = 0.f;
      bf16x8 Qf[4];
#pragma unroll
      for (int kk = 0; kk < 4; ++kk) Qf[kk] = *(const LAS bf16x8*)(Qs + t * 272 + (kk * 32 + fq * 8) * 2);
#pragma unroll
      for (int s2 = 0; s2 < 2; ++s2) { const int st = spq * 2 + s2; f32x4 acc = (f32x4){0.f, 0.f, 0.f, 0.f};
        if (st <= tt) {
#pragma unroll
          for (int kk = 0; kk < 4; ++kk) { const bf16x8 Kf = *(const LAS bf16x8*)(Ks + (st * 16 + fr) * 272 + (kk * 32 + fq * 8) * 2); acc = __builtin_amdgcn_mfma_f32_16x16x32_bf16(Kf, Qf[kk], acc, 0, 0, 0); }
        }
        float vv[4];
#pragma unroll
        for (int j = 0; j < 4; ++j) { const int s = st * 16 + fq * 4 + j; const float w = (s <= t) ? __expf(a_s[s] - gt) : 0.f; vv[j] = acc[j] * w; dsum += vv[j]; }
        *(LAS bf16x4*)(Ss + t * 144 + (st * 16 + fq * 4) * 2) = pack4(vv[0], vv[1], vv[2], vv[3]); }
      dsum += __shfl_xor(dsum, 16); dsum += __shfl_xor(dsum, 32);
      if (fq == 0) denp[spq * 64 + t] = dsum; }
    { const int t = tid >> 3, part = tid & 7; const bf16x8 q0 = *(const LAS bf16x8*)(Qs + t * 272 + part * 32), q1 = *(const LAS bf16x8*)(Qs + t * 272 + part * 32 + 16); float s = 0.f;
#pragma unroll
      for (int i = 0; i < 8; ++i) s += nvec[part * 16 + i] * bf2f((u16)q0[i]) + nvec[part * 16 + 8 + i] * bf2f((u16)q1[i]);
      s += __shfl_xor(s, 1); s += __shfl_xor(s, 2); s += __shfl_xor(s, 4);
      if (part == 0) nq_s[t] = s; }
    __syncthreads();
    const float decay = scal[0];
    { const int tt = wid & 3, vh = wid >> 2; const int t = tt * 16 + fr; const float spt = sp_s[t]; const float den = spt * nq_s[t] + denp[t] + denp[64 + t];
      const float rdn = 1.f / fmaxf(fabsf(den), em_s[t]);
      bf16x8 Qf[4], Sf[2];
#pragma unroll
      for (int kk = 0; kk < 4; ++kk) Qf[kk] = *(const LAS bf16x8*)(Qs + t * 272 + (kk * 32 + fq * 8) * 2);
#pragma unroll
      for (int ks = 0; ks < 2; ++ks) Sf[ks] = *(const LAS bf16x8*)(Ss + t * 144 + (ks * 32 + fq * 8) * 2);
      const int gp_ = ch * 64 + t, tok = dir ? T - 1 - gp_ : gp_; u16* hp = p.hdir + ((size_t)dir * NTOK + seqbase + tok) * 512 + h * 128 + fq * 4;
#pragma unroll
      for (int v4 = 0; v4 < 4; ++v4) { const int vt = vh * 4 + v4; f32x4 aS = (f32x4){0.f, 0.f, 0.f, 0.f}, aI = (f32x4){0.f, 0.f, 0.f, 0.f};
#pragma unroll
        for (int kk = 0; kk < 4; ++kk) { const bf16x8 Cf = *(const LAS bf16x8*)(Cs + (vt * 16 + fr) * 272 + (kk * 32 + fq * 8) * 2); aS = __builtin_amdgcn_mfma_f32_16x16x32_bf16(Cf, Qf[kk], aS, 0, 0, 0); }
#pragma unroll
        for (int ks = 0; ks < 2; ++ks) { const bf16x8 Vf = *(const LAS bf16x8*)(VTs + (vt * 16 + fr) * 144 + (ks * 32 + fq * 8) * 2); aI = __builtin_amdgcn_mfma_f32_16x16x32_bf16(Vf, Sf[ks], aI, 0, 0, 0); }
        const bf16x4 hv = pack4((spt * aS[0] + aI[0]) * rdn, (spt * aS[1] + aI[1]) * rdn, (spt * aS[2] + aI[2]) * rdn, (spt * aS[3] + aI[3]) * rdn);
        __hip_atomic_store((unsigned long long*)(hp + vt * 16), __builtin_bit_cast(unsigned long long, hv), __ATOMIC_RELAXED, __HIP_MEMORY_SCOPE_AGENT); } }
    float nsum = 0.f;
    { bf16x8 Vf[2];
#pragma unroll
      for (int ks = 0; ks < 2; ++ks) Vf[ks] = *(const LAS bf16x8*)(VTs + (wid * 16 + fr) * 144 + (ks * 32 + fq * 8) * 2);
#pragma unroll
      for (int kt = 0; kt < 8; ++kt) { accC[kt] *= decay;
#pragma unroll
        for (int ks = 0; ks < 2; ++ks) { const bf16x8 Kf = *(const LAS bf16x8*)(KTs + (kt * 16 + fr) * 144 + (ks * 32 + fq * 8) * 2); accC[kt] = __builtin_amdgcn_mfma_f32_16x16x32_bf16(Kf, Vf[ks], accC[kt], 0, 0, 0); } }
      if (tid < 128) {
#pragma unroll
        for (int q = 0; q < 8; ++q) { const bf16x8 kv = *(const LAS bf16x8*)(KTs + tid * 144 + q * 16);
#pragma unroll
          for (int i = 0; i < 8; ++i) nsum += bf2f((u16)kv[i]); } } }
    mst = scal[1];
    __syncthreads();
#pragma unroll
    for (int kt = 0; kt < 8; ++kt) *(LAS bf16x4*)(Cs + (wid * 16 + fr) * 272 + (kt * 16 + fq * 4) * 2) = pack4(accC[kt][0], accC[kt][1], accC[kt][2], accC[kt][3]);
    if (tid < 128) nvec[tid] = decay * nvec[tid] + nsum;
  }
#undef ML_ISSUE
  if (!lat) {
    float* cpb = p.out + O_SC + sidx * 16384; const unsigned coff = (unsigned)((wid * 16 + fr) * 128 + fq * 4);
#pragma unroll
    for (int kt = 0; kt < 8; ++kt) *(f32x4*)(cpb + (coff + kt * 16)) = accC[kt];
    __syncthreads();
    if (tid < 128) p.out[O_SN + sidx * 128 + tid] = nvec[tid];
    if (tid == 0) p.out[O_SM + sidx] = mst;
  }
  asm volatile("s_waitcnt vmcnt(0)" ::: "memory");
  __syncthreads();
  LAS unsigned* flag = (LAS unsigned*)(fl + 644);
  if (tid == 0) *flag = __hip_atomic_fetch_add(p.ctr + XB_MCNT + l * 144 + (lat ? 32 + b : b) * 4 + h, 1u, __ATOMIC_RELAXED, __HIP_MEMORY_SCOPE_AGENT);
  __syncthreads();
  if (*flag == 1u) {
    const int rsub = tid >> 4, cq = tid & 15; const float* g = p.g_mlstm + l * 128 + cq * 8;
    for (int r0 = 0; r0 < T; r0 += 32) {
      const size_t row = (size_t)(seqbase + r0 + rsub); const int c = h * 128 + cq * 8;
      const unsigned long long* pf = (const unsigned long long*)(p.hdir + row * 512 + c); const unsigned long long* pb = (const unsigned long long*)(p.hdir + ((size_t)NTOK + row) * 512 + c);
      unsigned long long f0 = __hip_atomic_load(pf, __ATOMIC_RELAXED, __HIP_MEMORY_SCOPE_AGENT), f1 = __hip_atomic_load(pf + 1, __ATOMIC_RELAXED, __HIP_MEMORY_SCOPE_AGENT);
      unsigned long long b0 = __hip_atomic_load(pb, __ATOMIC_RELAXED, __HIP_MEMORY_SCOPE_AGENT), b1 = __hip_atomic_load(pb + 1, __ATOMIC_RELAXED, __HIP_MEMORY_SCOPE_AGENT);
      const bf16x8 mo = *(const bf16x8*)(p.zA + row * ZLD + 3072 + c);
      const bf16x4 hf0 = __builtin_bit_cast(bf16x4, f0), hf1 = __builtin_bit_cast(bf16x4, f1), hb0 = __builtin_bit_cast(bf16x4, b0), hb1 = __builtin_bit_cast(bf16x4, b1);
      float s[8], ss = 0.f;
#pragma unroll
      for (int i = 0; i < 4; ++i) { s[i] = bf2f((u16)hf0[i]) + bf2f((u16)hb0[i]); s[i + 4] = bf2f((u16)hf1[i]) + bf2f((u16)hb1[i]); }
#pragma unroll
      for (int i = 0; i < 8; ++i) ss += s[i] * s[i];
      ss += __shfl_xor(ss, 1); ss += __shfl_xor(ss, 2); ss += __shfl_xor(ss, 4); ss += __shfl_xor(ss, 8);
      const float rstd = rsqrtf(ss * (1.f / 128.f) + EPS);
      f32x4 o0, o1;
#pragma unroll
      for (int i = 0; i < 4; ++i) { o0[i] = s[i] * rstd * g[i] * bf2f((u16)mo[i]); o1[i] = s[i + 4] * rstd * g[i + 4] * bf2f((u16)mo[i + 4]); }
      *(bf16x8*)(p.brin + ((size_t)2 * NTOK + row) * 512 + c) = pack8(o0, o1);
    }
  }
}

__device__ void mixers_phase(const Params& p, int ci, int l, LAS unsigned char* lds, int mask = 7) {
  __shared__ int s_item;
  const int tid = tid_opaque();
  for (;;) {
    __syncthreads();
    if (tid == 0) s_item = (int)atomicAdd(p.ctr + XB_CTR + ci, 1u);
    __syncthreads();
    const int item = s_item;
    if (item >= 768) break;
    const int ty = (item < 32 || (item >= 192 && item < 256)) ? 4 : ((item < 64 || (item >= 256 && item < 512)) ? 1 : 2);
    if (!(mask & ty)) continue;
    if (ty == 4) {
      OneSched S; int ld; float scale;
      if (item < 32) { const int b = item >> 3, mt = (item >> 1) & 3, nt = item & 1; ld = 2048; scale = 1.f / sqrtf(1024.f * 128.f);
        S.u.A = (const char*)(p.cs1024 + (size_t)mt * 256 * 2048); S.u.B = (const char*)(p.Yt + (size_t)32 * 512 * 512 + (size_t)b * 512 * 2048 + (size_t)nt * 256 * 2048);
        S.u.pm = NCTX + b * 1024 + mt * 256; S.u.pn = nt; S.u.aux = 0; }
      else { const int i2 = item - 192, b = i2 >> 1, nt = i2 & 1; ld = 512; scale = 1.f / sqrtf(256.f * 128.f);
        S.u.A = (const char*)p.cs256; S.u.B = (const char*)(p.Yt + (size_t)b * 512 * 512 + (size_t)nt * 256 * 512);
        S.u.pm = b * 256; S.u.pn = nt; S.u.aux = 0; }
      EpiFour E{p.brin + (size_t)NTOK * 512, scale};
      gemm_phase(lds, ld, ld, ld, S, E);
    } else if (ty == 1) mlstm_item(p, l, item < 64 ? item - 32 : 32 + (item - 256), lds);
    else attn_item(p, l, item < 192 ? item - 64 : 128 + (item - 512), lds);
  }
}

__device__ void mpost_phase(const Params& p, int l) {
  const int tid = tid_opaque(), wid = tid >> 6, lane = tid & 63;
  for (int row = blockIdx.x * 8 + wid; row < NTOK; row += gridDim.x * 8) {
    const bf16x8 hf = *(const bf16x8*)(p.hdir + (size_t)row * 512 + lane * 8), hb = *(const bf16x8*)(p.hdir + ((size_t)NTOK + row) * 512 + lane * 8);
    const bf16x8 mo = *(const bf16x8*)(p.zA + (size_t)row * ZLD + 3072 + lane * 8);
    float s[8], ss = 0.f;
#pragma unroll
    for (int i = 0; i < 8; ++i) { s[i] = bf2f((u16)hf[i]) + bf2f((u16)hb[i]); ss += s[i] * s[i]; }
    ss += __shfl_xor(ss, 1); ss += __shfl_xor(ss, 2); ss += __shfl_xor(ss, 4); ss += __shfl_xor(ss, 8);
    const float rstd = rsqrtf(ss * (1.f / 128.f) + EPS); const float* g = p.g_mlstm + l * 128 + (lane & 15) * 8; bf16x8 o;
#pragma unroll
    for (int i = 0; i < 8; ++i) o[i] = (short)f2bf(s[i] * rstd * g[i] * bf2f((u16)mo[i]));
    *(bf16x8*)(p.brin + ((size_t)2 * NTOK + row) * 512 + lane * 8) = o;
  }
}

__global__ void __launch_bounds__(512) fwd_megakernel(Params p_) {
  const Params& p = *(const Params*)(const __attribute__((address_space(4))) void*)__builtin_amdgcn_kernarg_segment_ptr();
  extern __shared__ __attribute__((aligned(16))) unsigned char shm_[];
  LAS unsigned char* lds = (LAS unsigned char*)shm_;
  cg::grid_group grid = cg::this_grid();
  const int G = gridDim.x, c = blockIdx.x;
  __shared__ uint4 xb_words; __shared__ int s_segdone[4];
  if (threadIdx.x == 0) xb_words = make_uint4(0u, 0u, 0u, 0u);
  if (threadIdx.x < 4) s_segdone[threadIdx.x] = 0;
  __syncthreads();
  const XcdBarrier xb = xcd_barrier_post(p.ctr, (volatile LAS unsigned*)&xb_words);
#define GSYNC() xcd_barrier(xb)
  if (p.out == nullptr) grid.sync();
  for (int ph = 0; ph < 25; ++ph) {
    const int l = ph == 0 ? 0 : (ph - 1) / 12, kind = ph == 0 ? -1 : (ph - 1) - l * 12;
    if (kind == 3 || kind == 9 || kind == 6 || (kind == 0 && l == 1)) continue;
    const float* md = p.mods + (size_t)l * 5 * 9216;
    int hl = -1, hs = 0;
    if (kind == -1) { phase0(p, lds); hl = 0; hs = 0; }
    else if (kind == 0) norm_phase(p, 0, 0, lds);
    else if (kind == 1 || kind == 10) {
      TileSched S{p.u, kind == 1 ? p.wt_ffn1_in : p.wt_ffn2_in, D, D, 48, 22, G, c}; EpiSwiglu E{p.zA}; gemm_phase(lds, D, D, D, S, E);
      if (kind == 1) { hl = l; hs = 1; } else if (l == 0) { hl = 1; hs = 0; }
    } else if (kind == 2 || kind == 11 || kind == 8) {
      const bool isout = kind == 8; const int Kd = isout ? D : DFF;
      TileSched S{isout ? p.hdir : p.zA, isout ? p.wt_out : (kind == 2 ? p.wt_ffn1_out : p.wt_ffn2_out), Kd, Kd, 48, 4, G, c};
      EpiResidNorm E{p, l, kind};
      gemm_phase(lds, Kd, Kd, Kd, S, E);
      if (kind == 2) { hl = l; hs = 1; } else if (l == 0) { hl = 1; hs = 0; }
    } else if (kind == 4) { TileSched S{p.u, p.wt_big, D, D, 48, 31, G, c}; EpiBig E{p.zA, p.gb, p.Yt, p.out, l, p.gate, p.b_mgate}; gemm_phase(lds, D, D, D, S, E); }
    else if (kind == 5) mixers_phase(p, l, l, lds);
    else if (kind == 6) mpost_phase(p, l);
    else { BranchSched S{p.brin, p.wt_br, G, c}; EpiBranch E{p.zA, p.gb, p.hdir}; gemm_phase(lds, 512, 512, 512, S, E); if (l == 0) { hl = 1; hs = 0; } }
    if (hl >= 0) prep_seg(p, hl, hs, lds, (volatile LAS int*)s_segdone);
    GSYNC();
  }
}


extern "C" void kernel_launch(void* const* d_in, const int* in_sizes, int n_in, void* d_out, int out_size, void* d_ws, size_t ws_size, hipStream_t stream) {
  static int grid_blocks = 0;
  if (!grid_blocks) {
    int dev = 0, cus = 0, per_cu = 0;
    hipGetDevice(&dev);
    hipDeviceGetAttribute(&cus, hipDeviceAttributeMultiprocessorCount, dev);
    hipFuncSetAttribute((const void*)fwd_megakernel, hipFuncAttributeMaxDynamicSharedMemorySize, LDS_BYTES);
    hipOccupancyMaxActiveBlocksPerMultiprocessor(&per_cu, (const void*)fwd_megakernel, 512, LDS_BYTES);
    if (per_cu < 1) per_cu = 1;
    grid_blocks = cus * 1;
    (void)hipGetLastError();
  }
  Params p{};
  const float** ip = (const float**)&p;
  for (int i = 0; i < 27; ++i) ip[i] = (const float*)d_in[i];
  p.out = (float*)d_out;
  char* w = (char*)d_ws; size_t off = 0;
  auto take = [&](size_t bytes) { char* r = w + off; off += (bytes + 255) & ~(size_t)255; return r; };
  p.wt_ffn1_in = (u16*)take((size_t)2 * DFF * D * 2); p.wt_ffn1_out = (u16*)take((size_t)D * DFF * 2);
  p.wt_ffn2_in = (u16*)take((size_t)2 * DFF * D * 2); p.wt_ffn2_out = (u16*)take((size_t)D * DFF * 2);
  p.wt_big = (u16*)take((size_t)NBIG * D * 2); p.wt_br = (u16*)take((size_t)3 * D * 512 * 2); p.wt_out = (u16*)take((size_t)D * D * 2);
  p.u = (u16*)take((size_t)NTOK * D * 2);
  p.zA = (u16*)take((size_t)NTOK * ZLD * 2); p.gb = (u16*)take((size_t)NTOK * GBLD * 2);
  p.Yt = (u16*)take((size_t)NTOK * 1024 * 2); p.brin = (u16*)take((size_t)3 * NTOK * 512 * 2); p.hdir = (u16*)take((size_t)2 * NTOK * 512 * 2);
  p.cs1024 = (u16*)take((size_t)1024 * 2048 * 2); p.cs256 = (u16*)take((size_t)256 * 512 * 2);
  p.mods = (float*)take((size_t)2 * 5 * 9216 * 4); p.gate = (float*)take((size_t)NTOK * 16 * 4); p.rope = (float*)take((size_t)1024 * 32 * 2 * 4);
  p.lam = (float*)take(256); p.part = (float*)take((size_t)6 * 48 * 4 * 256 * 4); p.ctr = (unsigned*)take(BAR_TOTAL_WORDS * 4);
  if (off > ws_size) { fprintf(stderr, "kernel_launch: workspace too small: need %zu have %zu\n", off, ws_size); return; }
  if (hipMemsetAsync(p.ctr, 0, BAR_TOTAL_WORDS * 4, stream) != hipSuccess) { fprintf(stderr, "memset failed\n"); return; }
  void* args[] = {&p};
  hipError_t e = hipLaunchCooperativeKernel((const void*)fwd_megakernel, dim3(grid_blocks), dim3(512), args, LDS_BYTES, stream);
  if (e != hipSuccess) fprintf(stderr, "cooperative launch failed: %s (grid %d)\n", hipGetErrorString(e), grid_blocks);
}
```

Baseline: 2.108 ms.

## Use 192-row M tiles for N=1024 GEMMs to fill all CUs

Adds an M-tile template parameter to the GEMM pipeline so it can use 192-row tiles instead of 256-row tiles. The residual-norm, output-projection and branch GEMMs (N=1024, only 4 column tiles) switch to 64x4 tiles, which spreads the work across more workgroups on a persistent grid. This changes the A-staging predicates, waitcnt values, epilogue indexing, partial-sum buffers and counter offsets to match. In exchange, each tile does less reuse per byte loaded, and the hand-tuned vmcnt/lgkmcnt counts and the partially predicated loads add a risk of synchronisation mistakes.

Measured after the change: 2.055 ms. -2.6%, faster.

```diff
diff --git a/kernel.hip b/kernel.hip
--- a/kernel.hip
+++ b/kernel.hip
@@ -50,7 +50,7 @@
 #define XCD_BAR_WORDS 3456
 #define XB_CTR      3520
 #define XB_PCNT     3584
-#define XB_MCNT     3904
+#define XB_MCNT     3968
 #define BAR_TOTAL_WORDS 4352
 #define XB_SPIN_CAP (1u << 18)
 __device__ __forceinline__ unsigned xb_ld(unsigned* p)              { return __hip_atomic_load(p, __ATOMIC_RELAXED, __HIP_MEMORY_SCOPE_AGENT); }
@@ -120,7 +120,7 @@
   pm = fm + ((wgid % nig) % gsz); pn = (wgid % nig) / gsz; return true;
 }
 
-template <class Sched, class Epi>
+template <int MT, class Sched, class Epi>
 __device__ __forceinline__ void gemm_phase(LAS unsigned char* lds, const int lda, const int ldb, const int K, const Sched& S, const Epi& E) {
   const int tid = tid_opaque(), wid = __builtin_amdgcn_readfirstlane(tid >> 6), lane = tid & 63, wr = wid >> 2, wc = wid & 3, fr = lane & 15, fq = lane >> 4;
   const int nt = K / BK;
@@ -129,39 +129,44 @@
   for (int i = 0; i < 2; ++i) { int R, C; stage_rc(tid * 16 + i * 8192, R, C); const int Rb = (R & ~31) + perm32(R & 31);
     voffA[i] = (unsigned)(R * lda + C) * 2u; voffB[i] = (unsigned)(Rb * ldb + C) * 2u; }
   const size_t kstep = (size_t)(BK * 2);
-  const size_t hstepA = (size_t)HALF * lda * 2, hstepB = (size_t)HALF * ldb * 2;
+  const size_t hstepA = (size_t)(MT * 32) * lda * 2, hstepB = (size_t)HALF * ldb * 2;
   const unsigned ldsw = (unsigned)wid * 1024u;
-  const int aoff = lds_byte(wr * 64 + fr, fq * 8), boff = lds_byte(wc * 32 + fr, fq * 8);
+  const int aoff = lds_byte(wr * (MT * 16) + fr, fq * 8), boff = lds_byte(wc * 32 + fr, fq * 8);
 #define PG8_SA(b, h) (((b) * 2 + (h)) * HTB)
 #define PG8_SB(b, h) ((4 + (b) * 2 + (h)) * HTB)
 #define PG8_STAGE(bufoff, gbase, voff) do { _Pragma("unroll") for (int _i = 0; _i < 2; ++_i) \
     __builtin_amdgcn_global_load_lds((const unsigned*)((const char*)(gbase) + (voff)[_i]), (LAS unsigned*)(lds + (bufoff) + ldsw + _i * 8192), 16, 0, 0); } while (0)
-#define PG8_LDA(dst, b, h) do { _Pragma("unroll") for (int m = 0; m < 4; ++m) _Pragma("unroll") for (int k = 0; k < 2; ++k) dst[m][k] = *(const LAS bf16x8*)(lds + PG8_SA(b, h) + aoff + m * 2048 + k * 1024); } while (0)
+#define PG8_STAGEA(bufoff, gbase, voff) do { _Pragma("unroll") for (int _i = 0; _i < 2; ++_i) if (MT == 4 || _i == 0 || wid < 4) \
+    __builtin_amdgcn_global_load_lds((const unsigned*)((const char*)(gbase) + (voff)[_i]), (LAS unsigned*)(lds + (bufoff) + ldsw + _i * 8192), 16, 0, 0); } while (0)
+#define PG8_LDA(dst, b, h) do { _Pragma("unroll") for (int m = 0; m < MT; ++m) _Pragma("unroll") for (int k = 0; k < 2; ++k) dst[m][k] = *(const LAS bf16x8*)(lds + PG8_SA(b, h) + aoff + m * 2048 + k * 1024); } while (0)
 #define PG8_LDB(dst, b, h) do { _Pragma("unroll") for (int n = 0; n < 2; ++n) _Pragma("unroll") for (int k = 0; k < 2; ++k) dst[n][k] = *(const LAS bf16x8*)(lds + PG8_SB(b, h) + boff + n * 2048 + k * 1024); } while (0)
-#define PG8_MMA(ai, bj, At, Bt) do { __builtin_amdgcn_s_setprio(1); _Pragma("unroll") for (int m = 0; m < 4; ++m) _Pragma("unroll") for (int n = 0; n < 2; ++n) _Pragma("unroll") for (int k = 0; k < 2; ++k) \
+#define PG8_MMA(ai, bj, At, Bt) do { __builtin_amdgcn_s_setprio(1); _Pragma("unroll") for (int m = 0; m < MT; ++m) _Pragma("unroll") for (int n = 0; n < 2; ++n) _Pragma("unroll") for (int k = 0; k < 2; ++k) \
     acc[ai][bj][m][n] = __builtin_amdgcn_mfma_f32_16x16x32_bf16(Bt[n][k], At[m][k], acc[ai][bj][m][n], 0, 0, 0); __builtin_amdgcn_s_setprio(0); } while (0)
 #define PG8_WAIT_V(n) asm volatile("s_waitcnt vmcnt(" #n ")" ::: "memory")
 #define PG8_WAIT_L(n) asm volatile("s_waitcnt lgkmcnt(" #n ")" ::: "memory")
+#define PG8_WAIT_VA do { if constexpr (MT == 4) asm volatile("s_waitcnt vmcnt(4)" ::: "memory"); else asm volatile("s_waitcnt vmcnt(3)" ::: "memory"); } while (0)
+#define PG8_WAIT_VB do { if constexpr (MT == 4) asm volatile("s_waitcnt vmcnt(6)" ::: "memory"); else asm volatile("s_waitcnt vmcnt(5)" ::: "memory"); } while (0)
+#define PG8_WAIT_LB do { if constexpr (MT == 4) asm volatile("s_waitcnt lgkmcnt(8)" ::: "memory"); else asm volatile("s_waitcnt lgkmcnt(6)" ::: "memory"); } while (0)
 #define PG8_BAR __builtin_amdgcn_s_barrier()
 #define PG8_SCHED __builtin_amdgcn_sched_barrier(0)
   GUnit cur, nxt; int ui = 0;
   if (!S.next(0, cur)) return;
-  f32x4 acc[2][2][4][2];
+  f32x4 acc[2][2][MT][2];
 #pragma unroll
   for (int a = 0; a < 2; ++a)
 #pragma unroll
     for (int b = 0; b < 2; ++b)
 #pragma unroll
-      for (int m = 0; m < 4; ++m)
+      for (int m = 0; m < MT; ++m)
 #pragma unroll
         for (int n = 0; n < 2; ++n) acc[a][b][m][n] = (f32x4){0.f, 0.f, 0.f, 0.f};
-  bf16x8 At[4][2], B0[2][2], B1[2][2];
+  bf16x8 At[MT][2], B0[2][2], B1[2][2];
   const char* cA = cur.A; const char* cB = cur.B;
-  PG8_STAGE(PG8_SB(0, 0), cB, voffB); PG8_STAGE(PG8_SA(0, 0), cA, voffA); PG8_STAGE(PG8_SB(0, 1), cB + hstepB, voffB); PG8_STAGE(PG8_SA(0, 1), cA + hstepA, voffA);
+  PG8_STAGE(PG8_SB(0, 0), cB, voffB); PG8_STAGEA(PG8_SA(0, 0), cA, voffA); PG8_STAGE(PG8_SB(0, 1), cB + hstepB, voffB); PG8_STAGEA(PG8_SA(0, 1), cA + hstepA, voffA);
   if (wr == 1) PG8_BAR;
-  PG8_WAIT_V(4); PG8_BAR;
-  PG8_STAGE(PG8_SB(1, 0), cB + kstep, voffB); PG8_STAGE(PG8_SA(1, 0), cA + kstep, voffA); PG8_STAGE(PG8_SB(1, 1), cB + hstepB + kstep, voffB);
-  PG8_WAIT_V(6); PG8_BAR;
+  PG8_WAIT_VA; PG8_BAR;
+  PG8_STAGE(PG8_SB(1, 0), cB + kstep, voffB); PG8_STAGEA(PG8_SA(1, 0), cA + kstep, voffA); PG8_STAGE(PG8_SB(1, 1), cB + hstepB + kstep, voffB);
+  PG8_WAIT_VB; PG8_BAR;
   for (;;) {
     const bool has_next = S.next(ui + 1, nxt);
     const char* nA = has_next ? nxt.A : cA; const char* nB = has_next ? nxt.B : cB;
@@ -170,22 +175,22 @@
       const char* a1 = cA + (size_t)(t + 1) * kstep;
       const char* a2 = last ? nA : cA + (size_t)(t + 2) * kstep; const char* b2 = last ? nB : cB + (size_t)(t + 2) * kstep;
       const char* a3 = a2 + kstep; const char* b3 = b2 + kstep;
-      PG8_LDB(B0, 0, 0); PG8_SCHED; PG8_LDA(At, 0, 0); PG8_STAGE(PG8_SA(1, 1), a1 + hstepA, voffA);
-      PG8_WAIT_L(8); PG8_BAR; PG8_WAIT_L(0); PG8_MMA(0, 0, At, B0); PG8_BAR; PG8_SCHED;
+      PG8_LDB(B0, 0, 0); PG8_SCHED; PG8_LDA(At, 0, 0); PG8_STAGEA(PG8_SA(1, 1), a1 + hstepA, voffA);
+      PG8_WAIT_LB; PG8_BAR; PG8_WAIT_L(0); PG8_MMA(0, 0, At, B0); PG8_BAR; PG8_SCHED;
       PG8_LDB(B1, 0, 1); PG8_STAGE(PG8_SB(0, 0), b2, voffB);
       PG8_BAR; PG8_WAIT_L(0); PG8_MMA(0, 1, At, B1); PG8_BAR;
-      PG8_LDA(At, 0, 1); PG8_STAGE(PG8_SA(0, 0), a2, voffA);
+      PG8_LDA(At, 0, 1); PG8_STAGEA(PG8_SA(0, 0), a2, voffA);
       PG8_BAR; PG8_WAIT_L(0); PG8_MMA(1, 0, At, B0); PG8_BAR; PG8_SCHED;
       PG8_STAGE(PG8_SB(0, 1), b2 + hstepB, voffB);
-      PG8_WAIT_V(6); PG8_BAR; PG8_MMA(1, 1, At, B1); PG8_BAR;
-      PG8_LDB(B0, 1, 0); PG8_SCHED; PG8_LDA(At, 1, 0); PG8_STAGE(PG8_SA(0, 1), a2 + hstepA, voffA);
-      PG8_WAIT_L(8); PG8_BAR; PG8_WAIT_L(0); PG8_MMA(0, 0, At, B0); PG8_BAR; PG8_SCHED;
+      PG8_WAIT_VB; PG8_BAR; PG8_MMA(1, 1, At, B1); PG8_BAR;
+      PG8_LDB(B0, 1, 0); PG8_SCHED; PG8_LDA(At, 1, 0); PG8_STAGEA(PG8_SA(0, 1), a2 + hstepA, voffA);
+      PG8_WAIT_LB; PG8_BAR; PG8_WAIT_L(0); PG8_MMA(0, 0, At, B0); PG8_BAR; PG8_SCHED;
       PG8_LDB(B1, 1, 1); PG8_STAGE(PG8_SB(1, 0), b3, voffB);
       PG8_BAR; PG8_WAIT_L(0); PG8_MMA(0, 1, At, B1); PG8_BAR;
-      PG8_LDA(At, 1, 1); PG8_STAGE(PG8_SA(1, 0), a3, voffA);
+      PG8_LDA(At, 1, 1); PG8_STAGEA(PG8_SA(1, 0), a3, voffA);
       PG8_BAR; PG8_WAIT_L(0); PG8_MMA(1, 0, At, B0); PG8_BAR; PG8_SCHED;
       PG8_STAGE(PG8_SB(1, 1), b3 + hstepB, voffB);
-      PG8_WAIT_V(6); PG8_BAR; PG8_MMA(1, 1, At, B1); PG8_BAR;
+      PG8_WAIT_VB; PG8_BAR; PG8_MMA(1, 1, At, B1); PG8_BAR;
     }
     if constexpr (!Epi::AFTER_DRAIN) E(acc, cur, wr, wc, fr, fq);
     if (!has_next) break;
@@ -194,7 +199,7 @@
 #pragma unroll
       for (int b = 0; b < 2; ++b)
 #pragma unroll
-        for (int m = 0; m < 4; ++m)
+        for (int m = 0; m < MT; ++m)
 #pragma unroll
           for (int n = 0; n < 2; ++n) acc[a][b][m][n] = (f32x4){0.f, 0.f, 0.f, 0.f};
     cur = nxt; cA = nA; cB = nB; ++ui;
@@ -206,6 +211,10 @@
 #undef PG8_SA
 #undef PG8_SB
 #undef PG8_STAGE
+#undef PG8_STAGEA
+#undef PG8_WAIT_VA
+#undef PG8_WAIT_VB
+#undef PG8_WAIT_LB
 #undef PG8_LDA
 #undef PG8_LDB
 #undef PG8_MMA
@@ -216,17 +225,17 @@
 }
 
 struct TileSched {
-  const u16* A; const u16* B; int lda, ldb, nM, nN, G, c;
+  const u16* A; const u16* B; int lda, ldb, nM, nN, G, c, bm;
   __device__ __forceinline__ bool next(int i, GUnit& u) const {
     int pm, pn; if (!tile_order(i * G + c, nM, nN, pm, pn)) return false;
-    u.pm = pm; u.pn = pn; u.aux = 0; u.A = (const char*)(A + (size_t)pm * BM * lda); u.B = (const char*)(B + (size_t)pn * BM * ldb); return true;
+    u.pm = pm; u.pn = pn; u.aux = 0; u.A = (const char*)(A + (size_t)pm * bm * lda); u.B = (const char*)(B + (size_t)pn * BM * ldb); return true;
   }
 };
 struct BranchSched {
   const u16* brin; const u16* wbr; int G, c;
   __device__ __forceinline__ bool next(int i, GUnit& u) const {
-    int pm, pn; const int ti = i / 3, br = i - ti * 3; if (!tile_order(ti * G + c, 48, 4, pm, pn)) return false;
-    u.pm = pm; u.pn = pn; u.aux = br; u.A = (const char*)(brin + (size_t)br * NTOK * 512 + (size_t)pm * BM * 512); u.B = (const char*)(wbr + (size_t)br * D * 512 + (size_t)pn * BM * 512); return true;
+    int pm, pn; const int ti = i / 3, br = i - ti * 3; if (!tile_order(ti * G + c, 64, 4, pm, pn)) return false;
+    u.pm = pm; u.pn = pn; u.aux = br; u.A = (const char*)(brin + (size_t)br * NTOK * 512 + (size_t)pm * 192 * 512); u.B = (const char*)(wbr + (size_t)br * D * 512 + (size_t)pn * BM * 512); return true;
   }
 };
 struct OneSched { GUnit u; __device__ __forceinline__ bool next(int i, GUnit& o) const { if (i != 0) return false; o = u; return true; } };
@@ -257,47 +266,42 @@
 struct EpiResidNorm {
   static constexpr bool AFTER_DRAIN = true;
   const Params& p; int l, kind;
-  __device__ __forceinline__ void fused(f32x4 (&acc)[2][2][4][2], const GUnit& un, int wr, int wc, int fr, int fq, LAS unsigned char* lds) const {
+  __device__ __forceinline__ void fused(f32x4 (&acc)[2][2][3][2], const GUnit& un, int wr, int wc, int fr, int fq, LAS unsigned char* lds) const {
     const bool isout = kind == 8, fin = (kind == 11 && l == 1), firstres = (l == 0 && kind == 2);
     const int use = l * 3 + (kind == 2 ? 0 : (isout ? 1 : 2)), nk = kind == 2 ? 1 : (isout ? 2 : 0), nl = kind == 11 ? l + 1 : l;
     float* x = p.out; const float* xc = firstres ? p.x_prompt : p.out; const float* xl = firstres ? p.x_sample : p.out + (size_t)NCTX * D;
     const float* gatev = p.mods + (size_t)l * 5 * 9216 + (isout ? 5 : (kind == 2 ? 2 : 8)) * 1024; const float coef = isout ? 1.0f : 0.5f;
     u16* u = p.u; const float* gn = fin ? p.g_final : p.g_norm + ((size_t)nl * 3 + nk) * D; const float* mdn = fin ? p.mods : p.mods + (size_t)nl * 5 * 9216 + nk * 3 * 1024;
-    float* part = p.part + (size_t)use * 48 * 4 * 256; unsigned* cnt = p.ctr + XB_PCNT + use * 48;
+    float* part = p.part + (size_t)use * 64 * 4 * 192; unsigned* cnt = p.ctr + XB_PCNT + use * 64;
     const int tid = tid_opaque();
-    const int row0 = un.pm * BM + wr * 64 + fr, col0 = un.pn * BM + wc * 32 + fq * 8;
-    const int cond = cond_of(un.pm * BM);
-    const float* gp = gatev + cond * 9216 + col0;
-    const float* xs = (un.pm < 32) ? xc : xl - (size_t)NCTX * D;
+    const int col0 = un.pn * BM + wc * 32 + fq * 8;
     LAS float* rp = (LAS float*)lds; LAS float* rs = rp + 1024;
-    f32x4 g[2][2];
-#pragma unroll
-    for (int bj = 0; bj < 2; ++bj)
-#pragma unroll
-      for (int n = 0; n < 2; ++n) g[bj][n] = coef * *(const f32x4*)(gp + bj * HALF + n * 4);
 #pragma unroll
     for (int ai = 0; ai < 2; ++ai)
 #pragma unroll
-      for (int m = 0; m < 4; ++m) {
-        f32x4 xv[2][2];
+      for (int m = 0; m < 3; ++m) {
+        const int rl = ai * 96 + wr * 48 + m * 16 + fr; const int row = un.pm * 192 + rl;
+        const float* xs = (row < NCTX ? xc + (size_t)row * D : xl + (size_t)(row - NCTX) * D) + col0;
+        const float* gp = gatev + cond_of(row) * 9216 + col0;
+        f32x4 xv[2][2], g[2][2];
 #pragma unroll
         for (int bj = 0; bj < 2; ++bj)
 #pragma unroll
-          for (int n = 0; n < 2; ++n) xv[bj][n] = *(const f32x4*)(xs + (size_t)(row0 + ai * HALF + m * 16) * D + col0 + bj * HALF + n * 4);
+          for (int n = 0; n < 2; ++n) { xv[bj][n] = *(const f32x4*)(xs + bj * HALF + n * 4); g[bj][n] = *(const f32x4*)(gp + bj * HALF + n * 4); }
         float s = 0.f;
 #pragma unroll
         for (int bj = 0; bj < 2; ++bj)
 #pragma unroll
-          for (int n = 0; n < 2; ++n) { const f32x4 xn = xv[bj][n] + g[bj][n] * acc[ai][bj][m][n]; acc[ai][bj][m][n] = xn;
+          for (int n = 0; n < 2; ++n) { const f32x4 xn = xv[bj][n] + coef * g[bj][n] * acc[ai][bj][m][n]; acc[ai][bj][m][n] = xn;
             s += xn[0] * xn[0] + xn[1] * xn[1] + xn[2] * xn[2] + xn[3] * xn[3];
-            if (!fin) *(f32x4*)(x + (size_t)(row0 + ai * HALF + m * 16) * D + col0 + bj * HALF + n * 4) = xn; }
+            if (!fin) *(f32x4*)(x + (size_t)row * D + col0 + bj * HALF + n * 4) = xn; }
         s += __shfl_xor(s, 16); s += __shfl_xor(s, 32);
-        if (fq == 0) rp[(ai * HALF + wr * 64 + m * 16 + fr) * 4 + wc] = s;
+        if (fq == 0) rp[rl * 4 + wc] = s;
       }
     __syncthreads();
-    float* slot = part + (size_t)(un.pm * 4) * 256;
-    if (tid < 256) { const float t = (rp[tid * 4] + rp[tid * 4 + 1]) + (rp[tid * 4 + 2] + rp[tid * 4 + 3]);
-      __hip_atomic_store(slot + un.pn * 256 + tid, t, __ATOMIC_RELAXED, __HIP_MEMORY_SCOPE_AGENT); }
+    float* slot = part + (size_t)(un.pm * 4) * 192;
+    if (tid < 192) { const float t = (rp[tid * 4] + rp[tid * 4 + 1]) + (rp[tid * 4 + 2] + rp[tid * 4 + 3]);
+      __hip_atomic_store(slot + un.pn * 192 + tid, t, __ATOMIC_RELAXED, __HIP_MEMORY_SCOPE_AGENT); }
     asm volatile("s_waitcnt vmcnt(0)" ::: "memory");
     __syncthreads();
     if (tid == 0) {
@@ -306,26 +310,30 @@
       while (__hip_atomic_load(cnt + un.pm, __ATOMIC_RELAXED, __HIP_MEMORY_SCOPE_AGENT) < 4u) { __builtin_amdgcn_s_sleep(1); if (++sp > (1u << 22)) break; }
     }
     __syncthreads();
-    if (tid < 256) { float t = 0.f;
-#pragma unroll
-      for (int q = 0; q < 4; ++q) t += __hip_atomic_load(slot + q * 256 + tid, __ATOMIC_RELAXED, __HIP_MEMORY_SCOPE_AGENT);
+    if (tid < 192) { float t = 0.f;
+#pragma unroll
+      for (int q = 0; q < 4; ++q) t += __hip_atomic_load(slot + q * 192 + tid, __ATOMIC_RELAXED, __HIP_MEMORY_SCOPE_AGENT);
       rs[tid] = rsqrtf(t * (1.f / 1024.f) + EPS); }
     __syncthreads();
-    const float* md = mdn + cond * 9216 + col0; const float* gnp = gn + col0;
-    f32x4 gw[2][2], sh[2][2];
+    const float* gnp = gn + col0;
+    f32x4 gw0[2][2];
 #pragma unroll
     for (int bj = 0; bj < 2; ++bj)
 #pragma unroll
-      for (int n = 0; n < 2; ++n) { gw[bj][n] = *(const f32x4*)(gnp + bj * HALF + n * 4);
-        if (!fin) { gw[bj][n] *= (1.f + *(const f32x4*)(md + 1024 + bj * HALF + n * 4)); sh[bj][n] = *(const f32x4*)(md + bj * HALF + n * 4); } }
+      for (int n = 0; n < 2; ++n) gw0[bj][n] = *(const f32x4*)(gnp + bj * HALF + n * 4);
 #pragma unroll
     for (int ai = 0; ai < 2; ++ai)
 #pragma unroll
-      for (int m = 0; m < 4; ++m) { const int rl = ai * HALF + wr * 64 + m * 16 + fr; const float rstd = rs[rl]; const unsigned eo = (unsigned)((un.pm * BM + rl) * D + col0);
-#pragma unroll
-        for (int bj = 0; bj < 2; ++bj) {
-          if (fin) { *(f32x4*)(x + (eo + bj * HALF)) = acc[ai][bj][m][0] * rstd * gw[bj][0]; *(f32x4*)(x + (eo + bj * HALF + 4)) = acc[ai][bj][m][1] * rstd * gw[bj][1]; }
-          else *(bf16x8*)(u + (eo + bj * HALF)) = pack8(acc[ai][bj][m][0] * rstd * gw[bj][0] + sh[bj][0], acc[ai][bj][m][1] * rstd * gw[bj][1] + sh[bj][1]); } }
+      for (int m = 0; m < 3; ++m) { const int rl = ai * 96 + wr * 48 + m * 16 + fr; const float rstd = rs[rl]; const int row = un.pm * 192 + rl; const unsigned eo = (unsigned)(row * D + col0);
+        if (fin) {
+#pragma unroll
+          for (int bj = 0; bj < 2; ++bj) { *(f32x4*)(x + (eo + bj * HALF)) = acc[ai][bj][m][0] * rstd * gw0[bj][0]; *(f32x4*)(x + (eo + bj * HALF + 4)) = acc[ai][bj][m][1] * rstd * gw0[bj][1]; }
+        } else { const float* md = mdn + cond_of(row) * 9216 + col0;
+#pragma unroll
+          for (int bj = 0; bj < 2; ++bj) { f32x4 o[2];
+#pragma unroll
+            for (int n = 0; n < 2; ++n) o[n] = acc[ai][bj][m][n] * rstd * gw0[bj][n] * (1.f + *(const f32x4*)(md + 1024 + bj * HALF + n * 4)) + *(const f32x4*)(md + bj * HALF + n * 4);
+            *(bf16x8*)(u + (eo + bj * HALF)) = pack8(o[0], o[1]); } } }
   }
 };
 struct EpiBig {
@@ -383,32 +391,30 @@
 struct EpiBranch {
   static constexpr bool AFTER_DRAIN = false;
   u16* tmp; const u16* gb; u16* merged;
-  __device__ __forceinline__ void operator()(const f32x4 (&acc)[2][2][4][2], const GUnit& u, int wr, int wc, int fr, int fq) const {
-    const int row0 = u.pm * BM + wr * 64 + fr, col0 = u.pn * BM + wc * 32 + fq * 8; const int br = u.aux;
+  __device__ __forceinline__ void operator()(const f32x4 (&acc)[2][2][3][2], const GUnit& u, int wr, int wc, int fr, int fq) const {
+    const int row0 = u.pm * 192 + wr * 48 + fr, col0 = u.pn * BM + wc * 32 + fq * 8; const int br = u.aux;
     u16* dst = br < 2 ? tmp : merged;
 #pragma unroll
-    for (int ai = 0; ai < 2; ++ai)
-#pragma unroll
-      for (int mp = 0; mp < 2; ++mp) {
-        bf16x8 g8[2][2], t8[2][2];
-#pragma unroll
-        for (int mm = 0; mm < 2; ++mm)
-#pragma unroll
-          for (int bj = 0; bj < 2; ++bj) { const int row = row0 + ai * HALF + (mp * 2 + mm) * 16, c = col0 + bj * HALF;
-            g8[mm][bj] = *(const bf16x8*)(gb + (size_t)row * GBLD + br * D + c);
-            if (br > 0) t8[mm][bj] = *(const bf16x8*)(tmp + (size_t)row * D + c); }
-#pragma unroll
-        for (int mm = 0; mm < 2; ++mm)
-#pragma unroll
-          for (int bj = 0; bj < 2; ++bj) { const int row = row0 + ai * HALF + (mp * 2 + mm) * 16, c = col0 + bj * HALF; const int m = mp * 2 + mm;
-            f32x4 r0, r1;
-#pragma unroll
-            for (int q = 0; q < 4; ++q) { r0[q] = bf2f((u16)g8[mm][bj][q]) * acc[ai][bj][m][0][q]; r1[q] = bf2f((u16)g8[mm][bj][q + 4]) * acc[ai][bj][m][1][q]; }
-            if (br > 0) {
-#pragma unroll
-              for (int q = 0; q < 4; ++q) { r0[q] += bf2f((u16)t8[mm][bj][q]); r1[q] += bf2f((u16)t8[mm][bj][q + 4]); } }
-            *(bf16x8*)(dst + (size_t)row * D + c) = pack8(r0, r1); }
-      }
+    for (int ai = 0; ai < 2; ++ai) {
+      bf16x8 g8[3][2], t8[3][2];
+#pragma unroll
+      for (int m = 0; m < 3; ++m)
+#pragma unroll
+        for (int bj = 0; bj < 2; ++bj) { const int row = row0 + ai * 96 + m * 16, c = col0 + bj * HALF;
+          g8[m][bj] = *(const bf16x8*)(gb + (size_t)row * GBLD + br * D + c);
+          if (br > 0) t8[m][bj] = *(const bf16x8*)(tmp + (size_t)row * D + c); }
+#pragma unroll
+      for (int m = 0; m < 3; ++m)
+#pragma unroll
+        for (int bj = 0; bj < 2; ++bj) { const int row = row0 + ai * 96 + m * 16, c = col0 + bj * HALF;
+          f32x4 r0, r1;
+#pragma unroll
+          for (int q = 0; q < 4; ++q) { r0[q] = bf2f((u16)g8[m][bj][q]) * acc[ai][bj][m][0][q]; r1[q] = bf2f((u16)g8[m][bj][q + 4]) * acc[ai][bj][m][1][q]; }
+          if (br > 0) {
+#pragma unroll
+            for (int q = 0; q < 4; ++q) { r0[q] += bf2f((u16)t8[m][bj][q]); r1[q] += bf2f((u16)t8[m][bj][q + 4]); } }
+          *(bf16x8*)(dst + (size_t)row * D + c) = pack8(r0, r1); }
+    }
   }
 };
 struct EpiFour {
@@ -901,7 +907,7 @@
         S.u.A = (const char*)p.cs256; S.u.B = (const char*)(p.Yt + (size_t)b * 512 * 512 + (size_t)nt * 256 * 512);
         S.u.pm = b * 256; S.u.pn = nt; S.u.aux = 0; }
       EpiFour E{p.brin + (size_t)NTOK * 512, scale};
-      gemm_phase(lds, ld, ld, ld, S, E);
+      gemm_phase<4>(lds, ld, ld, ld, S, E);
     } else if (ty == 1) mlstm_item(p, l, item < 64 ? item - 32 : 32 + (item - 256), lds);
     else attn_item(p, l, item < 192 ? item - 64 : 128 + (item - 512), lds);
   }
@@ -944,18 +950,18 @@
     if (kind == -1) { phase0(p, lds); hl = 0; hs = 0; }
     else if (kind == 0) norm_phase(p, 0, 0, lds);
     else if (kind == 1 || kind == 10) {
-      TileSched S{p.u, kind == 1 ? p.wt_ffn1_in : p.wt_ffn2_in, D, D, 48, 22, G, c}; EpiSwiglu E{p.zA}; gemm_phase(lds, D, D, D, S, E);
+      TileSched S{p.u, kind == 1 ? p.wt_ffn1_in : p.wt_ffn2_in, D, D, 48, 22, G, c, 256}; EpiSwiglu E{p.zA}; gemm_phase<4>(lds, D, D, D, S, E);
       if (kind == 1) { hl = l; hs = 1; } else if (l == 0) { hl = 1; hs = 0; }
     } else if (kind == 2 || kind == 11 || kind == 8) {
       const bool isout = kind == 8; const int Kd = isout ? D : DFF;
-      TileSched S{isout ? p.hdir : p.zA, isout ? p.wt_out : (kind == 2 ? p.wt_ffn1_out : p.wt_ffn2_out), Kd, Kd, 48, 4, G, c};
+      TileSched S{isout ? p.hdir : p.zA, isout ? p.wt_out : (kind == 2 ? p.wt_ffn1_out : p.wt_ffn2_out), Kd, Kd, 64, 4, G, c, 192};
       EpiResidNorm E{p, l, kind};
-      gemm_phase(lds, Kd, Kd, Kd, S, E);
+      gemm_phase<3>(lds, Kd, Kd, Kd, S, E);
       if (kind == 2) { hl = l; hs = 1; } else if (l == 0) { hl = 1; hs = 0; }
-    } else if (kind == 4) { TileSched S{p.u, p.wt_big, D, D, 48, 31, G, c}; EpiBig E{p.zA, p.gb, p.Yt, p.out, l, p.gate, p.b_mgate}; gemm_phase(lds, D, D, D, S, E); }
+    } else if (kind == 4) { TileSched S{p.u, p.wt_big, D, D, 48, 31, G, c, 256}; EpiBig E{p.zA, p.gb, p.Yt, p.out, l, p.gate, p.b_mgate}; gemm_phase<4>(lds, D, D, D, S, E); }
     else if (kind == 5) mixers_phase(p, l, l, lds);
     else if (kind == 6) mpost_phase(p, l);
-    else { BranchSched S{p.brin, p.wt_br, G, c}; EpiBranch E{p.zA, p.gb, p.hdir}; gemm_phase(lds, 512, 512, 512, S, E); if (l == 0) { hl = 1; hs = 0; } }
+    else { BranchSched S{p.brin, p.wt_br, G, c}; EpiBranch E{p.zA, p.gb, p.hdir}; gemm_phase<3>(lds, 512, 512, 512, S, E); if (l == 0) { hl = 1; hs = 0; } }
     if (hl >= 0) prep_seg(p, hl, hs, lds, (volatile LAS int*)s_segdone);
     GSYNC();
   }
```
